# Performance work log

Measured on AMD Instinct MI355X. Metric: run time of the kernel, lower is better.

## Reference

```python
"""Hybrid bidirectional encoder layer (Hymba-style parallel head groups) applied to two request batches with shared weights.

Inputs : x_prompt (BATCH, SEQ, D_MODEL), x_sample (DEC_BATCH, DEC_SEQ, D_MODEL), plus all layer weights.
Outputs: (y_prompt (BATCH, SEQ, D_MODEL), y_sample (DEC_BATCH, DEC_SEQ, D_MODEL)).

Per layer: h = RMSNorm(x); one combined input projection whose columns are split into
  [S5 input u | MLA query latent | MLA kv latent | MLA shared rotary key];
  head group A: bidirectional S5 diagonal complex SSM (groups of 16 channels, 64-dim state each) + GLU;
  head group B: multi-head latent attention with decoupled rotary key, dense bidirectional;
  each group output RMS-normalised, concatenated, one output projection, residual add;
  then RMSNorm -> gated MLP with centred depthwise conv (width 3) -> residual add.
Final RMSNorm.
"""
import math
import jax
import jax.numpy as jnp
from jax import lax


D_MODEL = 4096
BATCH = 2
SEQ = 8192
DEPTH = 1
DEC_BATCH = 2
DEC_SEQ = 4096

MIX_WIDTH = D_MODEL
SSM_WIDTH = MIX_WIDTH // 2
SSM_GROUP = 16
SSM_GROUPS = SSM_WIDTH // SSM_GROUP
SSM_STATE = 64
ATTN_WIDTH = MIX_WIDTH - SSM_WIDTH
V_HEAD_DIM = 128
N_HEADS = ATTN_WIDTH // V_HEAD_DIM
QK_NOPE_DIM = 128
QK_ROPE_DIM = 64
Q_LORA_RANK = 896
KV_LORA_RANK = 512
IN_COLS = SSM_WIDTH + Q_LORA_RANK + KV_LORA_RANK + QK_ROPE_DIM
D_FF = 11008
CONV_WIDTH = 3
Q_BLOCK = 128
ROPE_THETA = 10000.0
EPS = 1e-6


def rms_norm(x, g):
    xf = x.astype(jnp.float32)
    xf = xf * lax.rsqrt(jnp.mean(xf * xf, axis=-1, keepdims=True) + EPS)
    return (xf * g.astype(jnp.float32)).astype(x.dtype)


def rope_tables(length):
    inv = 1.0 / (ROPE_THETA ** (jnp.arange(0, QK_ROPE_DIM, 2, dtype=jnp.float32) / QK_ROPE_DIM))
    ang = jnp.arange(length, dtype=jnp.float32)[:, None] * inv[None, :]
    return jnp.cos(ang)[:, None, :], jnp.sin(ang)[:, None, :]


def apply_rope(x, cos, sin):
    xf = x.astype(jnp.float32)
    half = QK_ROPE_DIM // 2
    x1, x2 = xf[..., :half], xf[..., half:]
    return jnp.concatenate([x1 * cos - x2 * sin, x2 * cos + x1 * sin], axis=-1).astype(x.dtype)


def _ssm_combine(earlier, later):
    a_i, b_i = earlier
    a_j, b_j = later
    return a_j * a_i, a_j * b_i + b_j


def s5_mixer(u, a_re, a_im, b_re, b_im, c_re, c_im, log_dt, d_skip, glu_w):
    bsz, length, _ = u.shape
    uf = u.astype(jnp.float32).reshape(bsz, length, SSM_GROUPS, SSM_GROUP)
    lam = lax.complex(a_re.astype(jnp.float32), a_im.astype(jnp.float32))
    dt = jnp.exp(log_dt.astype(jnp.float32))[..., None]
    abar = jnp.exp(lam * dt)
    bmat = lax.complex(b_re.astype(jnp.float32), b_im.astype(jnp.float32))
    bbar = ((abar - 1.0) / lam)[..., None] * bmat
    cmat = lax.complex(c_re.astype(jnp.float32), c_im.astype(jnp.float32))
    uc = uf.astype(jnp.complex64)
    y = d_skip.astype(jnp.float32) * uf
    for direction in range(2):
        bu = jnp.einsum('blgh,gph->blgp', uc, bbar[direction])
        a_el = jnp.broadcast_to(abar[direction], bu.shape)
        _, states = lax.associative_scan(_ssm_combine, (a_el, bu), reverse=(direction == 1), axis=1)
        y = y + jnp.real(jnp.einsum('blgp,ghp->blgh', states, cmat[direction]))
    y = y.reshape(bsz, length, SSM_WIDTH).astype(u.dtype)
    g = jax.nn.gelu(y)
    return g * jax.nn.sigmoid(g @ glu_w)


def mla_mixer(q_lat, kv_lat, k_rope_raw, q_norm_g, w_q_up, kv_norm_g, w_kv_up):
    bsz, length, _ = q_lat.shape
    q = (rms_norm(q_lat, q_norm_g) @ w_q_up).reshape(bsz, length, N_HEADS, QK_NOPE_DIM + QK_ROPE_DIM)
    kv = (rms_norm(kv_lat, kv_norm_g) @ w_kv_up).reshape(bsz, length, N_HEADS, QK_NOPE_DIM + V_HEAD_DIM)
    cos, sin = rope_tables(length)
    q_nope = q[..., :QK_NOPE_DIM]
    q_rope = apply_rope(q[..., QK_NOPE_DIM:], cos, sin)
    k_nope = kv[..., :QK_NOPE_DIM]
    v = kv[..., QK_NOPE_DIM:]
    k_rope = apply_rope(k_rope_raw[:, :, None, :], cos, sin)[:, :, 0, :]
    qb = min(Q_BLOCK, length)
    nb = length // qb
    qn_blocks = q_nope.reshape(bsz, nb, qb, N_HEADS, QK_NOPE_DIM).swapaxes(0, 1)
    qr_blocks = q_rope.reshape(bsz, nb, qb, N_HEADS, QK_ROPE_DIM).swapaxes(0, 1)
    scale = (QK_NOPE_DIM + QK_ROPE_DIM) ** -0.5

    def attend(blk):
        qn, qr = blk
        s = jnp.einsum('bqhd,bkhd->bhqk', qn, k_nope) + jnp.einsum('bqhr,bkr->bhqk', qr, k_rope)
        p = jax.nn.softmax(s.astype(jnp.float32) * scale, axis=-1).astype(v.dtype)
        return jnp.einsum('bhqk,bkhd->bqhd', p, v)

    out = lax.map(attend, (qn_blocks, qr_blocks))
    return out.swapaxes(0, 1).reshape(bsz, length, ATTN_WIDTH)


def conv_ffn(h, w_up, w_gate, conv_w, conv_b, w_down):
    up = h @ w_up
    pad = jnp.pad(up, ((0, 0), (1, 1), (0, 0)))
    up = pad[:, :-2] * conv_w[0] + pad[:, 1:-1] * conv_w[1] + pad[:, 2:] * conv_w[2] + conv_b
    return (jax.nn.silu(up) * (h @ w_gate)) @ w_down


def encode(x, w_in, norm_mix_g, ssm_a_re, ssm_a_im, ssm_b_re, ssm_b_im, ssm_c_re, ssm_c_im,
           ssm_log_dt, ssm_d, ssm_glu_w, q_norm_g, w_q_up, kv_norm_g, w_kv_up, ssm_out_norm_g,
           attn_out_norm_g, w_out, norm_ffn_g, w_ffn_up, w_ffn_gate, ffn_conv_w, ffn_conv_b,
           w_ffn_down, norm_final_g):
    o1 = SSM_WIDTH
    o2 = o1 + Q_LORA_RANK
    o3 = o2 + KV_LORA_RANK
    for l in range(DEPTH):
        h = rms_norm(x, norm_mix_g[l])
        proj = h @ w_in[l]
        ssm_out = s5_mixer(proj[..., :o1], ssm_a_re[l], ssm_a_im[l], ssm_b_re[l], ssm_b_im[l],
                           ssm_c_re[l], ssm_c_im[l], ssm_log_dt[l], ssm_d[l], ssm_glu_w[l])
        attn_out = mla_mixer(proj[..., o1:o2], proj[..., o2:o3], proj[..., o3:],
                             q_norm_g[l], w_q_up[l], kv_norm_g[l], w_kv_up[l])
        merged = jnp.concatenate([rms_norm(ssm_out, ssm_out_norm_g[l]),
                                  rms_norm(attn_out, attn_out_norm_g[l])], axis=-1)
        x = x + merged @ w_out[l]
        x = x + conv_ffn(rms_norm(x, norm_ffn_g[l]), w_ffn_up[l], w_ffn_gate[l],
                         ffn_conv_w[l], ffn_conv_b[l], w_ffn_down[l])
    return rms_norm(x, norm_final_g)


def setup_inputs(seed: int = 0) -> dict:
    key = jax.random.key(seed)
    ks = jax.random.split(key, 32)
    f32 = jnp.float32

    def nrm(k, shape, scale):
        return jax.random.normal(k, shape, f32) * scale

    def gain(k, shape):
        return 1.0 + 0.02 * jax.random.normal(k, shape, f32)

    a_re = -0.5 + 0.01 * jax.random.normal(ks[4], (DEPTH, 2, SSM_GROUPS, SSM_STATE), f32)
    a_im = math.pi * jnp.arange(SSM_STATE, dtype=f32) + 0.01 * jax.random.normal(ks[5], (DEPTH, 2, SSM_GROUPS, SSM_STATE), f32)
    log_dt = jax.random.uniform(ks[10], (DEPTH, 2, SSM_GROUPS), f32, math.log(0.001), math.log(0.1))
    return {
        'x_prompt': jax.random.normal(ks[0], (BATCH, SEQ, D_MODEL), f32),
        'x_sample': jax.random.normal(ks[1], (DEC_BATCH, DEC_SEQ, D_MODEL), f32),
        'w_in': nrm(ks[2], (DEPTH, D_MODEL, IN_COLS), D_MODEL ** -0.5),
        'norm_mix_g': gain(ks[3], (DEPTH, D_MODEL)),
        'ssm_a_re': a_re,
        'ssm_a_im': a_im,
        'ssm_b_re': nrm(ks[6], (DEPTH, 2, SSM_GROUPS, SSM_STATE, SSM_GROUP), (2 * SSM_GROUP) ** -0.5),
        'ssm_b_im': nrm(ks[7], (DEPTH, 2, SSM_GROUPS, SSM_STATE, SSM_GROUP), (2 * SSM_GROUP) ** -0.5),
        'ssm_c_re': nrm(ks[8], (DEPTH, 2, SSM_GROUPS, SSM_GROUP, SSM_STATE), (2 * SSM_STATE) ** -0.5),
        'ssm_c_im': nrm(ks[9], (DEPTH, 2, SSM_GROUPS, SSM_GROUP, SSM_STATE), (2 * SSM_STATE) ** -0.5),
        'ssm_log_dt': log_dt,
        'ssm_d': nrm(ks[11], (DEPTH, SSM_GROUPS, SSM_GROUP), 1.0),
        'ssm_glu_w': nrm(ks[12], (DEPTH, SSM_WIDTH, SSM_WIDTH), SSM_WIDTH ** -0.5),
        'q_norm_g': gain(ks[13], (DEPTH, Q_LORA_RANK)),
        'w_q_up': nrm(ks[14], (DEPTH, Q_LORA_RANK, N_HEADS * (QK_NOPE_DIM + QK_ROPE_DIM)), Q_LORA_RANK ** -0.5),
        'kv_norm_g': gain(ks[15], (DEPTH, KV_LORA_RANK)),
        'w_kv_up': nrm(ks[16], (DEPTH, KV_LORA_RANK, N_HEADS * (QK_NOPE_DIM + V_HEAD_DIM)), KV_LORA_RANK ** -0.5),
        'ssm_out_norm_g': gain(ks[17], (DEPTH, SSM_WIDTH)),
        'attn_out_norm_g': gain(ks[18], (DEPTH, ATTN_WIDTH)),
        'w_out': nrm(ks[19], (DEPTH, MIX_WIDTH, D_MODEL), MIX_WIDTH ** -0.5),
        'norm_ffn_g': gain(ks[20], (DEPTH, D_MODEL)),
        'w_ffn_up': nrm(ks[21], (DEPTH, D_MODEL, D_FF), D_MODEL ** -0.5),
        'w_ffn_gate': nrm(ks[22], (DEPTH, D_MODEL, D_FF), D_MODEL ** -0.5),
        'ffn_conv_w': nrm(ks[23], (DEPTH, CONV_WIDTH, D_FF), CONV_WIDTH ** -0.5),
        'ffn_conv_b': nrm(ks[24], (DEPTH, D_FF), 0.02),
        'w_ffn_down': nrm(ks[25], (DEPTH, D_FF, D_MODEL), D_FF ** -0.5),
        'norm_final_g': gain(ks[26], (D_MODEL,)),
    }


def reference(x_prompt, x_sample, w_in, norm_mix_g, ssm_a_re, ssm_a_im, ssm_b_re, ssm_b_im,
              ssm_c_re, ssm_c_im, ssm_log_dt, ssm_d, ssm_glu_w, q_norm_g, w_q_up, kv_norm_g,
              w_kv_up, ssm_out_norm_g, attn_out_norm_g, w_out, norm_ffn_g, w_ffn_up, w_ffn_gate,
              ffn_conv_w, ffn_conv_b, w_ffn_down, norm_final_g):
    y_prompt = encode(x_prompt, w_in, norm_mix_g, ssm_a_re, ssm_a_im, ssm_b_re, ssm_b_im, ssm_c_re,
                      ssm_c_im, ssm_log_dt, ssm_d, ssm_glu_w, q_norm_g, w_q_up, kv_norm_g, w_kv_up,
                      ssm_out_norm_g, attn_out_norm_g, w_out, norm_ffn_g, w_ffn_up, w_ffn_gate,
                      ffn_conv_w, ffn_conv_b, w_ffn_down, norm_final_g)
    y_sample = encode(x_sample, w_in, norm_mix_g, ssm_a_re, ssm_a_im, ssm_b_re, ssm_b_im, ssm_c_re,
                      ssm_c_im, ssm_log_dt, ssm_d, ssm_glu_w, q_norm_g, w_q_up, kv_norm_g, w_kv_up,
                      ssm_out_norm_g, attn_out_norm_g, w_out, norm_ffn_g, w_ffn_up, w_ffn_gate,
                      ffn_conv_w, ffn_conv_b, w_ffn_down, norm_final_g)
    return (y_prompt, y_sample)
```

## Files before the change

### kernel.hip

```cpp
#include <hip/hip_runtime.h>
#include <hip/hip_bf16.h>
#include <cstdio>
#include <cstdint>

namespace pg8 {
#define PG8_LAS __attribute__((address_space(3)))
typedef unsigned short bf16_t;
typedef short bf16x8 __attribute__((ext_vector_type(8)));
typedef float f32x4 __attribute__((ext_vector_type(4)));
typedef float f32x2 __attribute__((ext_vector_type(2)));
typedef unsigned u32x4 __attribute__((ext_vector_type(4)));
typedef unsigned u32x2 __attribute__((ext_vector_type(2)));
constexpr int BM = 256, BK = 64, HALF = 128, HTB = HALF * BK * 2  , STAGE_BYTES = 8 * HTB, NXCD = 8, WGM = 8;

__host__ __device__ __forceinline__ int lds_byte(int r, int c) { const int st = (r >> 4) * 2 + (c >> 5), rr = r & 15, cc = c & 31, ob = rr * 64 + cc * 2; return st * 1024 + (ob ^ (((ob >> 9) & 1) << 5)); }
__host__ __device__ __forceinline__ void stage_rc(int b, int& R, int& C) { const int st = b / 1024, sb = b % 1024, swz = sb ^ (((sb >> 9) & 1) << 5); R = (st >> 1) * 16 + swz / 64; C = (st & 1) * 32 + (swz % 64) / 2; }
__host__ __device__ __forceinline__ int perm32(int rho) { const int n = rho >> 4, i = rho & 15; return 8 * (i >> 2) + 4 * n + (i & 3); }

struct Unit { int pm, pn; };
struct Gemm { const bf16_t* A; const bf16_t* Bt; int lda, ldb, K; };

struct StaticOrder {
    int nM, nN, nwg, G, c;
    __host__ __device__ void init(int M, int N, int G_, int c_) { nM = M / BM; nN = N / BM; nwg = nM * nN; G = G_; c = c_; }
    __host__ __device__ bool next(int i, Unit& u) const {
        const long L = (long)i * G + c; if (L >= nwg) return false;
        int wgid = (int)L; { const int q = nwg / NXCD, r = nwg % NXCD, xcd = wgid % NXCD, off = wgid / NXCD; wgid = (xcd < r ? xcd * (q + 1) : r * (q + 1) + (xcd - r) * q) + off; }
        const int nig = WGM * nN, gid = wgid / nig, fm = gid * WGM, gsz = (nM - fm) < WGM ? (nM - fm) : WGM;
        u.pm = fm + ((wgid % nig) % gsz); u.pn = (wgid % nig) / gsz; return true;
    }
};
struct ZeroOrder { int n, G, c; __host__ __device__ bool next(int i, Unit& u) const { const long L = (long)i * G + c; if (L >= n) return false; u.pm = 0; u.pn = 0; return true; } };
struct GroupOrder {
    int n, per, G, c;
    __host__ __device__ bool next(int i, Unit& u) const { const long L = (long)i * G + c; if (L >= n) return false; u.pm = (int)L; u.pn = (int)L / per; return true; }
};

__device__ __forceinline__ unsigned cvt_pk_bf16(float lo, float hi) { unsigned r; asm volatile("v_cvt_pk_bf16_f32 %0, %1, %2" : "=v"(r) : "v"(lo), "v"(hi)); return r; }
__device__ __forceinline__ u32x4 pack8(const f32x4 a, const f32x4 b) { u32x4 w; w.x = cvt_pk_bf16(a[0], a[1]); w.y = cvt_pk_bf16(a[2], a[3]); w.z = cvt_pk_bf16(b[0], b[1]); w.w = cvt_pk_bf16(b[2], b[3]); return w; }

template <class Epi, class Sched>
__device__ __forceinline__ void gemm_phase(PG8_LAS unsigned char* lds, const Gemm g, const Sched& S, const Epi& E) {
    int tid_l = threadIdx.x; asm volatile("" : "+v"(tid_l));
    const int tid = tid_l, wid = __builtin_amdgcn_readfirstlane(tid >> 6), lane = tid & 63, wr = wid >> 2, wc = wid & 3, fr = lane & 15, fq = lane >> 4;
    const int K = g.K, nt = K / BK;
    unsigned voffA[2], voffB[2];
#pragma unroll
    for (int i = 0; i < 2; ++i) { int R, C; stage_rc(tid * 16 + i * 8192, R, C); const int Rb = Epi::PERM ? ((R & ~31) + perm32(R & 31)) : R;
        voffA[i] = (unsigned)(R * g.lda + C) * 2u; voffB[i] = (unsigned)(Rb * g.ldb + C) * 2u; }
    asm volatile("" : "+v"(voffA[0]), "+v"(voffA[1]), "+v"(voffB[0]), "+v"(voffB[1]));
    const size_t kstep = (size_t)(BK * 2);
    const size_t hstepA = (size_t)HALF * g.lda * 2, hstepB = (size_t)HALF * g.ldb * 2;
    const size_t tstepA = 2 * hstepA, tstepB = 2 * hstepB;
    const unsigned ldsw = (unsigned)wid * 1024u;
    const int aoff = lds_byte(wr * 64 + fr, fq * 8), boff = lds_byte(wc * 32 + fr, fq * 8);
#define PG8_SA(b, h) (((b) * 2 + (h)) * HTB)
#define PG8_SB(b, h) ((4 + (b) * 2 + (h)) * HTB)
#define PG8_STAGE(bufoff, gbase, voff) do { _Pragma("unroll") for (int _i = 0; _i < 2; ++_i) \
        __builtin_amdgcn_global_load_lds((const unsigned*)((const char*)(gbase) + (voff)[_i]), (PG8_LAS unsigned*)(lds + (bufoff) + ldsw + _i * 8192), 16, 0, 0); } while (0)
#define PG8_LDA(dst, b, h) do { _Pragma("unroll") for (int m = 0; m < 4; ++m) _Pragma("unroll") for (int k = 0; k < 2; ++k) dst[m][k] = *(const PG8_LAS bf16x8*)(lds + PG8_SA(b, h) + aoff + m * 2048 + k * 1024); } while (0)
#define PG8_LDB(dst, b, h) do { _Pragma("unroll") for (int n = 0; n < 2; ++n) _Pragma("unroll") for (int k = 0; k < 2; ++k) dst[n][k] = *(const PG8_LAS bf16x8*)(lds + PG8_SB(b, h) + boff + n * 2048 + k * 1024); } while (0)
#define PG8_MMA(ai, bj, At, Bt) do { __builtin_amdgcn_s_setprio(1); _Pragma("unroll") for (int m = 0; m < 4; ++m) _Pragma("unroll") for (int n = 0; n < 2; ++n) _Pragma("unroll") for (int k = 0; k < 2; ++k) \
        acc[ai][bj][m][n] = __builtin_amdgcn_mfma_f32_16x16x32_bf16(Bt[n][k], At[m][k], acc[ai][bj][m][n], 0, 0, 0); __builtin_amdgcn_s_setprio(0); } while (0)
#define PG8_WAIT_V(n) asm volatile("s_waitcnt vmcnt(" #n ")" ::: "memory")
#define PG8_WAIT_L(n) asm volatile("s_waitcnt lgkmcnt(" #n ")" ::: "memory")
#define PG8_BAR __builtin_amdgcn_s_barrier()
#define PG8_SCHED __builtin_amdgcn_sched_barrier(0)
    Unit cur, nxt; int ui = 0;
    if (!S.next(0, cur)) return;
    f32x4 acc[2][2][4][2];
#pragma unroll
    for (int a = 0; a < 2; ++a)
#pragma unroll
        for (int b = 0; b < 2; ++b)
#pragma unroll
            for (int m = 0; m < 4; ++m)
#pragma unroll
                for (int n = 0; n < 2; ++n) acc[a][b][m][n] = (f32x4){0.f, 0.f, 0.f, 0.f};
    bf16x8 At[4][2], B0[2][2], B1[2][2];
    const char* cA = (const char*)g.A + (size_t)cur.pm * tstepA; const char* cB = (const char*)g.Bt + (size_t)cur.pn * tstepB;
    PG8_STAGE(PG8_SB(0, 0), cB, voffB); PG8_STAGE(PG8_SB(0, 1), cB + hstepB, voffB); PG8_STAGE(PG8_SA(0, 0), cA, voffA); PG8_STAGE(PG8_SA(0, 1), cA + hstepA, voffA);
    if (wr == 1) PG8_BAR;
    PG8_WAIT_V(2); PG8_BAR;
    PG8_STAGE(PG8_SB(1, 0), cB + kstep, voffB); PG8_STAGE(PG8_SA(1, 0), cA + kstep, voffA); PG8_STAGE(PG8_SB(1, 1), cB + hstepB + kstep, voffB);
    PG8_WAIT_V(6); PG8_BAR;
    for (;;) {
        const bool has_next = S.next(ui + 1, nxt);
        const char* nA = has_next ? (const char*)g.A + (size_t)nxt.pm * tstepA : cA; const char* nB = has_next ? (const char*)g.Bt + (size_t)nxt.pn * tstepB : cB;
#pragma unroll 1
        for (int t = 0; t < nt; t += 2) {
            const bool last = (t == nt - 2);
            if constexpr (Epi::MIDK) { if (t == (nt >> 1)) E.midk(acc, cur, wr, fr); }
            const char* a1 = cA + (size_t)(t + 1) * kstep;
            const char* a2 = last ? nA : cA + (size_t)(t + 2) * kstep; const char* b2 = last ? nB : cB + (size_t)(t + 2) * kstep;
            const char* a3 = a2 + kstep; const char* b3 = b2 + kstep;
            PG8_LDB(B0, 0, 0); PG8_LDB(B1, 0, 1); PG8_SCHED; PG8_LDA(At, 0, 0); PG8_STAGE(PG8_SA(1, 1), a1 + hstepA, voffA);
            PG8_WAIT_V(8); PG8_WAIT_L(0); PG8_BAR; PG8_MMA(0, 0, At, B0); PG8_MMA(0, 1, At, B1); PG8_BAR; PG8_SCHED;
            PG8_LDA(At, 0, 1); PG8_STAGE(PG8_SB(0, 0), b2, voffB); PG8_STAGE(PG8_SB(0, 1), b2 + hstepB, voffB); PG8_STAGE(PG8_SA(0, 0), a2, voffA);
            PG8_WAIT_V(8); PG8_WAIT_L(0); PG8_BAR; PG8_MMA(1, 0, At, B0); PG8_MMA(1, 1, At, B1); PG8_BAR; PG8_SCHED;
            PG8_LDB(B0, 1, 0); PG8_LDB(B1, 1, 1); PG8_SCHED; PG8_LDA(At, 1, 0); PG8_STAGE(PG8_SA(0, 1), a2 + hstepA, voffA);
            PG8_WAIT_V(8); PG8_WAIT_L(0); PG8_BAR; PG8_MMA(0, 0, At, B0); PG8_MMA(0, 1, At, B1); PG8_BAR; PG8_SCHED;
            PG8_LDA(At, 1, 1); PG8_STAGE(PG8_SB(1, 0), b3, voffB); PG8_STAGE(PG8_SB(1, 1), b3 + hstepB, voffB); PG8_STAGE(PG8_SA(1, 0), a3, voffA);
            PG8_WAIT_V(8); PG8_WAIT_L(0); PG8_BAR; PG8_MMA(1, 0, At, B0); PG8_MMA(1, 1, At, B1); PG8_BAR; PG8_SCHED;
        }
        if (wr == 0) PG8_BAR;
        E(acc, cur, wr, wc, fr, fq);
        if (!has_next) break;
#pragma unroll
        for (int a = 0; a < 2; ++a)
#pragma unroll
            for (int b = 0; b < 2; ++b)
#pragma unroll
                for (int m = 0; m < 4; ++m)
#pragma unroll
                    for (int n = 0; n < 2; ++n) acc[a][b][m][n] = (f32x4){0.f, 0.f, 0.f, 0.f};
        cur = nxt; cA = nA; cB = nB; ++ui;
        if (wr == 1) PG8_BAR;
    }
    PG8_WAIT_V(0);
    PG8_BAR;
#undef PG8_SA
#undef PG8_SB
#undef PG8_STAGE
#undef PG8_LDA
#undef PG8_LDB
#undef PG8_MMA
#undef PG8_WAIT_V
#undef PG8_WAIT_L
#undef PG8_BAR
#undef PG8_SCHED
}
}

constexpr int T = 24576, DM = 4096, DFF = 11008;
constexpr int NCHUNK = T / 16;
constexpr int QLAT = 896, KVLAT = 512, QW = 3072, KVW = 4096, MIXW = 2048;
constexpr float EPS = 1e-6f;
__device__ __forceinline__ int pos_of(int r) { return r < 16384 ? (r & 8191) : (r & 4095); }
__device__ __forceinline__ int len_of(int r) { return r < 16384 ? 8192 : 4096; }

typedef unsigned short bf16;
#define GAS __attribute__((address_space(1)))
#define LAS __attribute__((address_space(3)))
typedef unsigned v4u __attribute__((ext_vector_type(4)));
typedef unsigned v2u __attribute__((ext_vector_type(2)));
typedef float f32x4 __attribute__((ext_vector_type(4)));
typedef float f32x2 __attribute__((ext_vector_type(2)));
typedef short bf16x8 __attribute__((ext_vector_type(8)));

__device__ __forceinline__ unsigned f2bf(float f) { unsigned u = __builtin_bit_cast(unsigned, f); return (u + 0x7fffu + ((u >> 16) & 1u)) >> 16; }
__device__ __forceinline__ unsigned pk2(float lo, float hi) { return f2bf(lo) | (f2bf(hi) << 16); }
__device__ __forceinline__ float bf2f(unsigned short b) { return __builtin_bit_cast(float, (unsigned)b << 16); }
__device__ __forceinline__ float bflo(unsigned w) { return __builtin_bit_cast(float, w << 16); }
__device__ __forceinline__ float bfhi(unsigned w) { return __builtin_bit_cast(float, w & 0xffff0000u); }
__device__ __forceinline__ float sigmoidf_fast(float x) { return __builtin_amdgcn_rcpf(1.0f + __builtin_amdgcn_exp2f(-1.4426950408889634f * x)); }
__device__ __forceinline__ float gelu_tanh(float y) { const float in = 1.5957691216057308f * (y + 0.044715f * y * y * y); return y * sigmoidf_fast(in); }

namespace pg8 {
#define EPI_ROWS const int row0 = u.pm * 256 + wr * 64 + fr
__device__ __forceinline__ float sq8(const f32x4 a, const f32x4 b) { return (a[0] * a[0] + a[1] * a[1]) + (a[2] * a[2] + a[3] * a[3]) + (b[0] * b[0] + b[1] * b[1]) + (b[2] * b[2] + b[3] * b[3]); }
__device__ __forceinline__ float red_fq(float s) { s += __shfl_xor(s, 16); s += __shfl_xor(s, 32); return s; }

__device__ __forceinline__ f32x4 rope4(const f32x4 v, const f32x4 cs) { f32x4 o; o[0] = v[0] * cs[0] - v[1] * cs[1]; o[1] = v[1] * cs[0] + v[0] * cs[1]; o[2] = v[2] * cs[2] - v[3] * cs[3]; o[3] = v[3] * cs[2] + v[2] * cs[3]; return o; }

#define LAUNDER(p) asm volatile("" : "+v"(p))
struct EpiNull { static constexpr bool PERM = true, MIDK = false;
    __device__ __forceinline__ void midk(f32x4 (&)[2][2][4][2], const Unit&, int, int) const {}
    __device__ __forceinline__ void operator()(const f32x4 (&acc)[2][2][4][2], const Unit& u, int wr, int wc, int fr, int fq) const {
#pragma unroll
        for (int ai = 0; ai < 2; ++ai)
#pragma unroll
            for (int bj = 0; bj < 2; ++bj)
                asm volatile("" :: "v"(acc[ai][bj][0][0]), "v"(acc[ai][bj][0][1]), "v"(acc[ai][bj][1][0]), "v"(acc[ai][bj][1][1]), "v"(acc[ai][bj][2][0]), "v"(acc[ai][bj][2][1]), "v"(acc[ai][bj][3][0]), "v"(acc[ai][bj][3][1]));
    } };
struct EpiWin {
    static constexpr bool PERM = true, MIDK = false;
    const float* rstd_x; bf16_t* X; bf16_t* qlat; bf16_t* kvlat; bf16_t* krope; float* stQ; float* stKV; const float* ropetab;
    __device__ __forceinline__ void midk(f32x4 (&)[2][2][4][2], const Unit&, int, int) const {}
    __device__ __forceinline__ void operator()(const f32x4 (&acc)[2][2][4][2], const Unit& u, int wr, int wc, int fr, int fq) const {
        EPI_ROWS; const int tile = u.pn;
        const GAS float* rsp = (const GAS float*)(rstd_x + row0); LAUNDER(rsp);
        if (tile < 8) {
            const int c0 = tile * 256 + wc * 32 + 8 * fq;
            GAS bf16_t* xp0 = (GAS bf16_t*)X + ((size_t)((c0 >> 4) * NCHUNK + (row0 >> 4)) * 512 + 256 + (row0 & 15) * 16 + (c0 & 15)); LAUNDER(xp0);
#pragma unroll
            for (int ai = 0; ai < 2; ++ai)
#pragma unroll
                for (int m = 0; m < 4; ++m) { const float rs = rsp[ai * 128 + m * 16];
#pragma unroll
                    for (int bj = 0; bj < 2; ++bj)
                        *(GAS u32x4*)(xp0 + ((size_t)(bj * 8) * NCHUNK + ai * 8 + m) * 512) = pack8(acc[ai][bj][m][0] * rs, acc[ai][bj][m][1] * rs); }
        } else if (tile < 14) {
            const bool isq = tile < 12; const int tl = isq ? tile - 8 : tile - 12; const int ld = isq ? QLAT : KVLAT;
            const int c0 = tl * 256 + wc * 32 + 8 * fq;
            GAS bf16_t* op = (GAS bf16_t*)(isq ? qlat : kvlat) + (size_t)row0 * ld + c0; GAS float* sp = (GAS float*)(isq ? stQ + (size_t)row0 * 16 : stKV + (size_t)row0 * 8) + tl * 4 + wc; LAUNDER(op); LAUNDER(sp);
#pragma unroll
            for (int ai = 0; ai < 2; ++ai)
#pragma unroll
                for (int m = 0; m < 4; ++m) { const float rs = rsp[ai * 128 + m * 16]; float ss = 0.f;
#pragma unroll
                    for (int bj = 0; bj < 2; ++bj) { const f32x4 v0 = acc[ai][bj][m][0] * rs, v1 = acc[ai][bj][m][1] * rs; ss += sq8(v0, v1);
                        if (c0 + bj * 128 < ld) *(GAS u32x4*)(op + (size_t)(ai * 128 + m * 16) * ld + bj * 128) = pack8(v0, v1); }
                    ss = red_fq(ss); if (fq == 0) sp[(size_t)(ai * 128 + m * 16) * (isq ? 16 : 8)] = ss; }
        } else {
            if (wc < 2) { const int c = wc * 32 + 8 * fq;
                GAS bf16_t* op = (GAS bf16_t*)krope + (size_t)row0 * 64 + c; LAUNDER(op);
#pragma unroll
                for (int ai = 0; ai < 2; ++ai)
#pragma unroll
                    for (int m = 0; m < 4; ++m) { const int row = row0 + ai * 128 + m * 16; const float rs = rsp[ai * 128 + m * 16]; const int pos = pos_of(row);
                        const f32x4 cs0 = *(const GAS f32x4*)((const GAS float*)ropetab + (size_t)pos * 64 + c), cs1 = *(const GAS f32x4*)((const GAS float*)ropetab + (size_t)pos * 64 + c + 4);
                        const f32x4 v0 = rope4(acc[ai][0][m][0] * rs, cs0), v1 = rope4(acc[ai][0][m][1] * rs, cs1);
                        *(GAS u32x4*)(op + (size_t)(ai * 128 + m * 16) * 64) = pack8(v0, v1); } }
        }
    }
};
struct EpiSsm1 {
    static constexpr bool PERM = true, MIDK = false;
    bf16_t* X;
    __device__ __forceinline__ void midk(f32x4 (&)[2][2][4][2], const Unit&, int, int) const {}
    __device__ __forceinline__ void operator()(const f32x4 (&acc)[2][2][4][2], const Unit& u, int wr, int wc, int fr, int fq) const {
        EPI_ROWS; GAS bf16_t* op = (GAS bf16_t*)X + (size_t)row0 * 512 + wc * 32 + 8 * fq; LAUNDER(op);
#pragma unroll
        for (int ai = 0; ai < 2; ++ai)
#pragma unroll
            for (int m = 0; m < 4; ++m)
#pragma unroll
                for (int bj = 0; bj < 2; ++bj) *(GAS u32x4*)(op + (size_t)(ai * 128 + m * 16) * 512 + bj * 128) = pack8(acc[ai][bj][m][0], acc[ai][bj][m][1]);
    }
};
struct EpiSsm2 {
    static constexpr bool PERM = true, MIDK = false;
    bf16_t* gact;
    __device__ __forceinline__ void midk(f32x4 (&)[2][2][4][2], const Unit&, int, int) const {}
    __device__ __forceinline__ void operator()(const f32x4 (&acc)[2][2][4][2], const Unit& u, int wr, int wc, int fr, int fq) const {
        EPI_ROWS; const int g = u.pn; const int c0 = wc * 32 + 8 * fq;
        GAS bf16_t* op = (GAS bf16_t*)gact + ((size_t)(row0 - g * NCHUNK) * 16 + (c0 >> 4)) * MIXW + g * 16 + (c0 & 15); LAUNDER(op);
#pragma unroll
        for (int ai = 0; ai < 2; ++ai)
#pragma unroll
            for (int m = 0; m < 4; ++m)
#pragma unroll
                for (int bj = 0; bj < 2; ++bj) { f32x4 v0 = acc[ai][bj][m][0], v1 = acc[ai][bj][m][1];
#pragma unroll
                    for (int e = 0; e < 4; ++e) { v0[e] = gelu_tanh(v0[e]); v1[e] = gelu_tanh(v1[e]); }
                    *(GAS u32x4*)(op + ((size_t)(ai * 128 + m * 16) * 16 + bj * 8) * MIXW) = pack8(v0, v1); }
    }
};
struct EpiQ {
    static constexpr bool PERM = true, MIDK = false;
    const float* rstd_q; bf16_t* q; const float* ropetab;
    __device__ __forceinline__ void midk(f32x4 (&)[2][2][4][2], const Unit&, int, int) const {}
    __device__ __forceinline__ void operator()(const f32x4 (&acc)[2][2][4][2], const Unit& u, int wr, int wc, int fr, int fq) const {
        EPI_ROWS; const GAS float* rsp = (const GAS float*)(rstd_q + row0); GAS bf16_t* op = (GAS bf16_t*)q + (size_t)row0 * QW + u.pn * 256 + wc * 32 + 8 * fq; LAUNDER(rsp); LAUNDER(op);
#pragma unroll
        for (int ai = 0; ai < 2; ++ai)
#pragma unroll
            for (int m = 0; m < 4; ++m) { const int row = row0 + ai * 128 + m * 16; const float rs = rsp[ai * 128 + m * 16]; const int pos = pos_of(row);
#pragma unroll
                for (int bj = 0; bj < 2; ++bj) { const int strip = 8 * u.pn + 4 * bj + wc, s6 = strip % 6;
                    f32x4 v0 = acc[ai][bj][m][0] * rs, v1 = acc[ai][bj][m][1] * rs;
                    if (s6 >= 4) { const int pc = (s6 - 4) * 32 + 8 * fq;
                        const f32x4 cs0 = *(const GAS f32x4*)((const GAS float*)ropetab + (size_t)pos * 64 + pc), cs1 = *(const GAS f32x4*)((const GAS float*)ropetab + (size_t)pos * 64 + pc + 4);
                        v0 = rope4(v0, cs0); v1 = rope4(v1, cs1); }
                    *(GAS u32x4*)(op + (size_t)(ai * 128 + m * 16) * QW + bj * 128) = pack8(v0, v1); } }
    }
};
struct EpiKV {
    static constexpr bool PERM = true, MIDK = false;
    const float* rstd_kv; bf16_t* kv;
    __device__ __forceinline__ void midk(f32x4 (&)[2][2][4][2], const Unit&, int, int) const {}
    __device__ __forceinline__ void operator()(const f32x4 (&acc)[2][2][4][2], const Unit& u, int wr, int wc, int fr, int fq) const {
        EPI_ROWS; const GAS float* rsp = (const GAS float*)(rstd_kv + row0); GAS bf16_t* op = (GAS bf16_t*)kv + (size_t)row0 * KVW + u.pn * 256 + wc * 32 + 8 * fq; LAUNDER(rsp); LAUNDER(op);
#pragma unroll
        for (int ai = 0; ai < 2; ++ai)
#pragma unroll
            for (int m = 0; m < 4; ++m) { const float rs = rsp[ai * 128 + m * 16];
#pragma unroll
                for (int bj = 0; bj < 2; ++bj) *(GAS u32x4*)(op + (size_t)(ai * 128 + m * 16) * KVW + bj * 128) = pack8(acc[ai][bj][m][0] * rs, acc[ai][bj][m][1] * rs); }
    }
};
struct EpiGlu {
    static constexpr bool PERM = true, MIDK = false;
    const bf16_t* gact; bf16_t* merged; float* stA;
    __device__ __forceinline__ void midk(f32x4 (&)[2][2][4][2], const Unit&, int, int) const {}
    __device__ __forceinline__ void operator()(const f32x4 (&acc)[2][2][4][2], const Unit& u, int wr, int wc, int fr, int fq) const {
        EPI_ROWS; const int c0 = u.pn * 256 + wc * 32 + 8 * fq;
        const GAS bf16_t* gp = (const GAS bf16_t*)gact + (size_t)row0 * MIXW + c0; GAS bf16_t* op = (GAS bf16_t*)merged + (size_t)row0 * DM + c0; GAS float* sp = (GAS float*)stA + (size_t)row0 * 32 + u.pn * 4 + wc; LAUNDER(gp); LAUNDER(op); LAUNDER(sp);
#pragma unroll
        for (int ai = 0; ai < 2; ++ai)
#pragma unroll
            for (int m = 0; m < 4; ++m) { float ss = 0.f;
#pragma unroll
                for (int bj = 0; bj < 2; ++bj) {
                    const u32x4 gw = *(const GAS u32x4*)(gp + (size_t)(ai * 128 + m * 16) * MIXW + bj * 128);
                    f32x4 v0, v1; const f32x4 a0 = acc[ai][bj][m][0], a1 = acc[ai][bj][m][1];
                    v0[0] = bflo(gw.x) * sigmoidf_fast(a0[0]); v0[1] = bfhi(gw.x) * sigmoidf_fast(a0[1]); v0[2] = bflo(gw.y) * sigmoidf_fast(a0[2]); v0[3] = bfhi(gw.y) * sigmoidf_fast(a0[3]);
                    v1[0] = bflo(gw.z) * sigmoidf_fast(a1[0]); v1[1] = bfhi(gw.z) * sigmoidf_fast(a1[1]); v1[2] = bflo(gw.w) * sigmoidf_fast(a1[2]); v1[3] = bfhi(gw.w) * sigmoidf_fast(a1[3]);
                    ss += sq8(v0, v1);
                    *(GAS u32x4*)(op + (size_t)(ai * 128 + m * 16) * DM + bj * 128) = pack8(v0, v1); }
                ss = red_fq(ss); if (fq == 0) sp[(size_t)(ai * 128 + m * 16) * 32] = ss; }
    }
};
struct EpiWout {
    static constexpr bool PERM = true, MIDK = true;
    const float* xp; const float* xs; const float* r2; const float* ratio; bf16_t* x1b; float* stA;
    __device__ __forceinline__ void midk(f32x4 (&acc)[2][2][4][2], const Unit& u, int wr, int fr) const {
        EPI_ROWS; const GAS float* rp = (const GAS float*)(ratio + row0); LAUNDER(rp);
#pragma unroll
        for (int ai = 0; ai < 2; ++ai)
#pragma unroll
            for (int m = 0; m < 4; ++m) { const float rt = rp[ai * 128 + m * 16];
#pragma unroll
                for (int bj = 0; bj < 2; ++bj)
#pragma unroll
                    for (int n = 0; n < 2; ++n) acc[ai][bj][m][n] *= rt; }
    }
    __device__ __forceinline__ void operator()(const f32x4 (&acc)[2][2][4][2], const Unit& u, int wr, int wc, int fr, int fq) const {
        EPI_ROWS; const int c0 = u.pn * 256 + wc * 32 + 8 * fq; const int rowt = u.pm * 256;
        const GAS float* xin = (const GAS float*)(rowt < 16384 ? xp + (size_t)row0 * DM : xs + (size_t)(row0 - 16384) * DM) + c0;
        const GAS float* rsp = (const GAS float*)(r2 + row0); GAS bf16_t* bo = (GAS bf16_t*)x1b + (size_t)row0 * DM + c0; GAS float* sp = (GAS float*)stA + (size_t)row0 * 64 + u.pn * 4 + wc;
        LAUNDER(xin); LAUNDER(rsp); LAUNDER(bo); LAUNDER(sp);
#pragma unroll
        for (int ai = 0; ai < 2; ++ai)
#pragma unroll
            for (int m = 0; m < 4; ++m) { const float rs = rsp[ai * 128 + m * 16]; float ss = 0.f; const size_t ro = (size_t)(ai * 128 + m * 16) * DM;
#pragma unroll
                for (int bj = 0; bj < 2; ++bj) {
                    const f32x4 v0 = *(const GAS f32x4*)(xin + ro + bj * 128) + acc[ai][bj][m][0] * rs, v1 = *(const GAS f32x4*)(xin + ro + bj * 128 + 4) + acc[ai][bj][m][1] * rs;
                    ss += sq8(v0, v1);
                    *(GAS u32x4*)(bo + ro + bj * 128) = pack8(v0, v1); }
                ss = red_fq(ss); if (fq == 0) sp[(size_t)(ai * 128 + m * 16) * 64] = ss; }
    }
};
__device__ __forceinline__ float dpp_ror1(float v) { return __builtin_bit_cast(float, __builtin_amdgcn_update_dpp(0, __builtin_bit_cast(int, v), 0x121, 0xf, 0xf, false)); }
__device__ __forceinline__ float dpp_rol1(float v) { return __builtin_bit_cast(float, __builtin_amdgcn_update_dpp(0, __builtin_bit_cast(int, v), 0x12f, 0xf, 0xf, false)); }
struct EpiFfnA {
    static constexpr bool PERM = true, MIDK = false;
    const float* rstd; int row_base; bf16_t* act; bf16_t* halo_up; bf16_t* halo_gate; const float* cw; const float* cb;
    __device__ __forceinline__ void midk(f32x4 (&)[2][2][4][2], const Unit&, int, int) const {}
    __device__ __forceinline__ void operator()(const f32x4 (&acc)[2][2][4][2], const Unit& u, int wr, int wc, int fr, int fq) const {
        EPI_ROWS; const int f0 = u.pn * 128 + wc * 32 + 8 * fq;
        const GAS float* rsp = (const GAS float*)(rstd + row_base + row0); GAS bf16_t* actp = (GAS bf16_t*)act + (size_t)row0 * DFF + f0;
        const int strip0 = u.pm * 4 + wr;
        GAS bf16_t* hup_p = (GAS bf16_t*)halo_up + (size_t)strip0 * 4 * DFF + f0; GAS bf16_t* hg_p = (GAS bf16_t*)halo_gate + (size_t)strip0 * 2 * DFF + f0;
        const GAS float* cwp = (const GAS float*)(cw + f0); const GAS float* cbp = (const GAS float*)(cb + f0);
        asm volatile("" : "+v"(rsp), "+v"(actp), "+v"(hup_p), "+v"(hg_p), "+v"(cwp), "+v"(cbp));
#pragma unroll
        for (int ai = 0; ai < 2; ++ai) {
            float rs[4];
#pragma unroll
            for (int m = 0; m < 4; ++m) rs[m] = rsp[ai * 128 + m * 16];
#pragma unroll
            for (int n = 0; n < 2; ++n) {
                const f32x4 w0 = *(const GAS f32x4*)(cwp + 4 * n), w1 = *(const GAS f32x4*)(cwp + DFF + 4 * n), w2 = *(const GAS f32x4*)(cwp + 2 * DFF + 4 * n), wb = *(const GAS f32x4*)(cbp + 4 * n);
                f32x4 res[4], Uu[4];
#pragma unroll
                for (int e = 0; e < 4; ++e) {
                    float U[4], R[4], L[4];
#pragma unroll
                    for (int m = 0; m < 4; ++m) { U[m] = acc[ai][0][m][n][e] * rs[m]; R[m] = dpp_ror1(U[m]); L[m] = dpp_rol1(U[m]); Uu[m][e] = U[m]; }
#pragma unroll
                    for (int m = 0; m < 4; ++m) {
                        const float prev = (fr == 0) ? R[m > 0 ? m - 1 : 0] : R[m];
                        const float next = (fr == 15) ? L[m < 3 ? m + 1 : 3] : L[m];
                        const float cv = w0[e] * prev + w1[e] * U[m] + w2[e] * next + wb[e];
                        res[m][e] = cv * sigmoidf_fast(cv) * (acc[ai][1][m][n][e] * rs[m]);
                    }
                }
#pragma unroll
                for (int m = 0; m < 4; ++m) {
                    const bool edge = (m == 0 && fr == 0) || (m == 3 && fr == 15);
                    if (!edge) { u32x2 w; w.x = cvt_pk_bf16(res[m][0], res[m][1]); w.y = cvt_pk_bf16(res[m][2], res[m][3]); *(GAS u32x2*)(actp + (size_t)(ai * 128 + m * 16) * DFF + 4 * n) = w; }
                    if (m == 0 || m == 3) {
                        const int hs = (m == 0) ? (fr == 0 ? 0 : (fr == 1 ? 1 : -1)) : (fr == 14 ? 2 : (fr == 15 ? 3 : -1));
                        if (hs >= 0) { u32x2 w; w.x = cvt_pk_bf16(Uu[m][0], Uu[m][1]); w.y = cvt_pk_bf16(Uu[m][2], Uu[m][3]);
                            *(GAS u32x2*)(hup_p + ((size_t)(ai * 2) * 4 + hs) * DFF + 4 * n) = w;
                            if (hs == 0 || hs == 3) { const f32x4 gv = acc[ai][1][m][n] * rs[m]; u32x2 wg; wg.x = cvt_pk_bf16(gv[0], gv[1]); wg.y = cvt_pk_bf16(gv[2], gv[3]);
                                *(GAS u32x2*)(hg_p + ((size_t)(ai * 2) * 2 + (hs == 3 ? 1 : 0)) * DFF + 4 * n) = wg; } }
                    }
                }
            }
        }
    }
};
struct EpiDown {
    static constexpr bool PERM = true, MIDK = false;
    bf16_t* xb; int row_base; float* stA;
    __device__ __forceinline__ void midk(f32x4 (&)[2][2][4][2], const Unit&, int, int) const {}
    __device__ __forceinline__ void operator()(const f32x4 (&acc)[2][2][4][2], const Unit& u, int wr, int wc, int fr, int fq) const {
        EPI_ROWS; GAS bf16_t* xo = (GAS bf16_t*)xb + (size_t)(row_base + row0) * DM + u.pn * 256 + wc * 32 + 8 * fq; GAS float* sp = (GAS float*)stA + (size_t)(row_base + row0) * 64 + u.pn * 4 + wc; LAUNDER(xo); LAUNDER(sp);
#pragma unroll
        for (int ai = 0; ai < 2; ++ai)
#pragma unroll
            for (int m = 0; m < 4; ++m) { float ss = 0.f; const size_t ro = (size_t)(ai * 128 + m * 16) * DM;
#pragma unroll
                for (int bj = 0; bj < 2; ++bj) { GAS bf16_t* p = xo + ro + bj * 128; const u32x4 w = *(const GAS u32x4*)p; const f32x4 a0 = acc[ai][bj][m][0], a1 = acc[ai][bj][m][1];
                    f32x4 v0, v1; v0[0] = bflo(w.x) + a0[0]; v0[1] = bfhi(w.x) + a0[1]; v0[2] = bflo(w.y) + a0[2]; v0[3] = bfhi(w.y) + a0[3];
                    v1[0] = bflo(w.z) + a1[0]; v1[1] = bfhi(w.z) + a1[1]; v1[2] = bflo(w.w) + a1[2]; v1[3] = bfhi(w.w) + a1[3];
                    ss += sq8(v0, v1); *(GAS u32x4*)p = pack8(v0, v1); }
                ss = red_fq(ss); if (fq == 0) sp[(size_t)(ai * 128 + m * 16) * 64] = ss; }
    }
};
#undef EPI_ROWS
}

namespace attn {
using s16x4  = __attribute__((ext_vector_type(4))) short;
using f32x16 = __attribute__((ext_vector_type(16))) float;
using u32x4  = __attribute__((ext_vector_type(4))) unsigned;
constexpr int NW = 8, QBLK = 32, KVBLK = 64;
constexpr float SCALE = 0.07216878364870322f;
constexpr float THR = 8.f;
constexpr int LDQ = 3072, LDK = 4096, LDR = 64, LDO = 4096;
constexpr int SHM_V = KVBLK * 128 * 2, SHM_K = KVBLK * 128 * 2, SHM_R = KVBLK * 64 * 2;
constexpr int OFF_V = 0, OFF_K = 2 * SHM_V, OFF_R = OFF_K + 2 * SHM_K, OFF_WS = OFF_R + 2 * SHM_R, OFF_QR = OFF_WS + NW * 64 * 4, SHM_ATTN = OFF_QR + NW * 4096;
#define KSWZ(row, colB) ((row) * 256 + ((colB) ^ (((row) & 7) << 4)))
#define RSWZ(row, ch) ((row) * 128 + ((((ch) ^ (((row) >> 1) & 7))) << 4))
#define SBAR() __builtin_amdgcn_sched_barrier(0)
__device__ __forceinline__ int crow(int r, int hi) { return (r & 3) + 8 * (r >> 2) + 4 * hi; }
__device__ __forceinline__ unsigned cvtpk(float lo, float hi) { unsigned r; asm volatile("v_cvt_pk_bf16_f32 %0, %1, %2" : "=v"(r) : "v"(lo), "v"(hi)); return r; }

__device__ __forceinline__ void partialSM(f32x16& p0, f32x16& p1, float& m_reg, float& mn, float& alpha) {
  constexpr float C = SCALE * 1.4426950408889634f;
  float pmax = p0[0];
#pragma unroll
  for (int r = 1; r < 16; ++r) pmax = fmaxf(pmax, p0[r]);
#pragma unroll
  for (int r = 0; r < 16; ++r) pmax = fmaxf(pmax, p1[r]);
  { auto rr = __builtin_amdgcn_permlane32_swap(__float_as_uint(pmax), __float_as_uint(pmax), false, false);
    pmax = fmaxf(__uint_as_float(rr[0]), __uint_as_float(rr[1])); }
  if (__builtin_expect(__all(pmax - m_reg <= THR / SCALE), 1)) { mn = m_reg; alpha = 1.f; }
  else { mn = fmaxf(m_reg, pmax); alpha = __builtin_amdgcn_exp2f((m_reg - mn) * C); m_reg = mn; }
  float mnC = -mn * C;
#pragma unroll
  for (int r = 0; r < 16; ++r) p0[r] = fmaf(p0[r], C, mnC);
#pragma unroll
  for (int r = 0; r < 16; ++r) p1[r] = fmaf(p1[r], C, mnC);
#pragma unroll
  for (int r = 0; r < 16; ++r) p0[r] = __builtin_amdgcn_exp2f(p0[r]);
}
__device__ __forceinline__ void finishSM(f32x16& p0, f32x16& p1, float alpha, float& l_reg, bf16x8& pa0, bf16x8& pa1, bf16x8& pa2, bf16x8& pa3) {
#pragma unroll
  for (int r = 0; r < 16; ++r) p1[r] = __builtin_amdgcn_exp2f(p1[r]);
  float ps = 0;
#pragma unroll
  for (int r = 0; r < 16; ++r) ps += p0[r];
#pragma unroll
  for (int r = 0; r < 16; ++r) ps += p1[r];
  { auto rr = __builtin_amdgcn_permlane32_swap(__float_as_uint(ps), __float_as_uint(ps), false, false);
    ps = __uint_as_float(rr[0]) + __uint_as_float(rr[1]); }
  l_reg = l_reg * alpha + ps;
#define PK4(P, BASE, OUT) do { unsigned a0 = cvtpk(P[BASE + 0], P[BASE + 1]), a1 = cvtpk(P[BASE + 2], P[BASE + 3]);   \
    unsigned b0 = cvtpk(P[BASE + 4], P[BASE + 5]), b1 = cvtpk(P[BASE + 6], P[BASE + 7]);                              \
    auto r0 = __builtin_amdgcn_permlane32_swap(a0, b0, false, false); auto r1 = __builtin_amdgcn_permlane32_swap(a1, b1, false, false); \
    u32x4 w = {r0[0], r1[0], r0[1], r1[1]}; OUT = *reinterpret_cast<bf16x8*>(&w); } while (0)
  PK4(p0, 0, pa0); PK4(p0, 8, pa1); PK4(p1, 0, pa2); PK4(p1, 8, pa3);
#undef PK4
}
__device__ __forceinline__ void qkt(f32x16& p0, f32x16& p1, const char* Ks, const char* Rs, const bf16x8* qr, const char* qrl, int r32, int hi) {
  p0 = f32x16{}; p1 = f32x16{};
#pragma unroll
  for (int g4 = 0; g4 < 2; ++g4) {
#pragma unroll
    for (int dd = 0; dd < 4; ++dd) { const int d0 = g4 * 4 + dd; const int cb = (d0 * 16 + hi * 8) * 2;
      bf16x8 b0 = *reinterpret_cast<const bf16x8*>(Ks + KSWZ(r32, cb));
      bf16x8 b1 = *reinterpret_cast<const bf16x8*>(Ks + KSWZ(32 + r32, cb));
      p0 = __builtin_amdgcn_mfma_f32_32x32x16_bf16(b0, qr[d0], p0, 0, 0, 0);
      p1 = __builtin_amdgcn_mfma_f32_32x32x16_bf16(b1, qr[d0], p1, 0, 0, 0); }
    SBAR();
  }
#pragma unroll
  for (int d0 = 0; d0 < 4; ++d0) { const int ch = d0 * 2 + hi;
    bf16x8 b0 = *reinterpret_cast<const bf16x8*>(Rs + RSWZ(r32, ch));
    bf16x8 b1 = *reinterpret_cast<const bf16x8*>(Rs + RSWZ(32 + r32, ch));
    const bf16x8 qf = *reinterpret_cast<const bf16x8*>(qrl + d0 * 1024);
    p0 = __builtin_amdgcn_mfma_f32_32x32x16_bf16(b0, qf, p0, 0, 0, 0);
    p1 = __builtin_amdgcn_mfma_f32_32x32x16_bf16(b1, qf, p1, 0, 0, 0); }
}
__device__ __forceinline__ int v_st(int k, int c) { const int kk = (k & ~0xC) | ((k & 4) << 1) | ((k & 8) >> 1); return ((kk >> 3) * 4 + (c >> 5)) * 512 + ((kk & 7) * 32 + (c & 31)) * 2; }
__device__ __forceinline__ int v_rd_base(int lane) { return ((lane & 3) << 3) | (((lane >> 2) & 3) << 6) | (((lane >> 4) & 1) << 5) | (((lane >> 5) & 1) << 8); }
constexpr int v_rd_off(int d0, int ks, int half) { return d0 * 512 + ks * 4096 + half * 2048; }
template <int OFF> __device__ __forceinline__ s16x4 tr_read(int vb) {
  s16x4 r; asm volatile("ds_read_b64_tr_b16 %0, %1 offset:%2" : "=&v"(r) : "v"(vb), "i"(OFF) : "memory"); return r;
}
template <int D0> __device__ __forceinline__ void pv_one(f32x16& od, int vb, bf16x8 pa0, bf16x8 pa1, bf16x8 pa2, bf16x8 pa3) {
  const s16x4 l0 = tr_read<v_rd_off(D0, 0, 0)>(vb), h0 = tr_read<v_rd_off(D0, 0, 1)>(vb), l1 = tr_read<v_rd_off(D0, 1, 0)>(vb), h1 = tr_read<v_rd_off(D0, 1, 1)>(vb);
  const s16x4 l2 = tr_read<v_rd_off(D0, 2, 0)>(vb), h2 = tr_read<v_rd_off(D0, 2, 1)>(vb), l3 = tr_read<v_rd_off(D0, 3, 0)>(vb), h3 = tr_read<v_rd_off(D0, 3, 1)>(vb);
  asm volatile("s_waitcnt lgkmcnt(0)" ::: "memory"); SBAR();
#define PK(L, H) (bf16x8){L[0], L[1], L[2], L[3], H[0], H[1], H[2], H[3]}
  od = __builtin_amdgcn_mfma_f32_32x32x16_bf16(pa0, PK(l0, h0), od, 0, 0, 0);
  od = __builtin_amdgcn_mfma_f32_32x32x16_bf16(pa1, PK(l1, h1), od, 0, 0, 0);
  od = __builtin_amdgcn_mfma_f32_32x32x16_bf16(pa2, PK(l2, h2), od, 0, 0, 0);
  od = __builtin_amdgcn_mfma_f32_32x32x16_bf16(pa3, PK(l3, h3), od, 0, 0, 0);
#undef PK
}
__device__ __forceinline__ void pv_d0(f32x16* o, int vb, bf16x8 pa0, bf16x8 pa1, bf16x8 pa2, bf16x8 pa3) {
  pv_one<0>(o[0], vb, pa0, pa1, pa2, pa3); pv_one<1>(o[1], vb, pa0, pa1, pa2, pa3); pv_one<2>(o[2], vb, pa0, pa1, pa2, pa3); pv_one<3>(o[3], vb, pa0, pa1, pa2, pa3);
}

__device__ __forceinline__ void attn_unit(const bf16* __restrict__ Qb, const bf16* __restrict__ Kh, const bf16* __restrict__ Vh, const bf16* __restrict__ Rh,
                                          bf16* __restrict__ Ob, float* __restrict__ st, int seq, char* lds) {
  int tid_l = threadIdx.x; asm volatile("" : "+v"(tid_l));
  const int tid = tid_l, wid = tid >> 6, lane = tid & 63, r32 = lane & 31, hi = lane >> 5;
  char* V_lds = lds + OFF_V; char* K_lds = lds + OFF_K; char* R_lds = lds + OFF_R;
  float* ws = (float*)(lds + OFF_WS) + wid * 64; float* li_l = ws; float* al_l = ws + 32;
  float m_reg = -1e30f, l_reg = 0; f32x16 o[4] = {}; bf16x8 qr[8];
  const bf16* Qw = Qb + (long)(wid * QBLK + r32) * LDQ + hi * 8;
#pragma unroll
  for (int d0 = 0; d0 < 8; ++d0) qr[d0] = *reinterpret_cast<const bf16x8*>(Qw + d0 * 16);
  char* qrl = lds + OFF_QR + wid * 4096 + lane * 16;
#pragma unroll
  for (int d0 = 0; d0 < 4; ++d0) *reinterpret_cast<bf16x8*>(qrl + d0 * 1024) = *reinterpret_cast<const bf16x8*>(Qw + (8 + d0) * 16);
  const int sr = tid >> 4, sc = (tid & 15) * 8, vst0 = v_st(sr, sc), vst1 = v_st(32 + sr, sc);
  const int rr_ = tid >> 3, rch = tid & 7, rst = RSWZ(rr_, rch);
  const int vb0 = (int)(uintptr_t)V_lds + v_rd_base(lane);
  struct { bf16x8 vs0, vs1, ks0, ks1, rs0; } sr_[1];
#define SLOAD(i, k0) do { sr_[i].vs0 = *reinterpret_cast<const bf16x8*>(&Vh[(long)((k0) + sr) * LDK + sc]); sr_[i].vs1 = *reinterpret_cast<const bf16x8*>(&Vh[(long)((k0) + 32 + sr) * LDK + sc]); \
    sr_[i].ks0 = *reinterpret_cast<const bf16x8*>(&Kh[(long)((k0) + sr) * LDK + sc]); sr_[i].ks1 = *reinterpret_cast<const bf16x8*>(&Kh[(long)((k0) + 32 + sr) * LDK + sc]); \
    sr_[i].rs0 = *reinterpret_cast<const bf16x8*>(&Rh[(long)((k0) + rr_) * LDR + rch * 8]); } while (0)
#define SWRITE(b, i) do { *(bf16x8*)(V_lds + (b) * SHM_V + vst0) = sr_[i].vs0;          \
    *(bf16x8*)(V_lds + (b) * SHM_V + vst1) = sr_[i].vs1; int kc = sc * 2;               \
    *(bf16x8*)(K_lds + (b) * SHM_K + KSWZ(sr, kc)) = sr_[i].ks0;                       \
    *(bf16x8*)(K_lds + (b) * SHM_K + KSWZ(32 + sr, kc)) = sr_[i].ks1;                  \
    *(bf16x8*)(R_lds + (b) * SHM_R + rst) = sr_[i].rs0; } while (0)
#define SWAIT() asm volatile("s_waitcnt vmcnt(0)" ::: "memory")
#define RESC(a) do { if (__any((a) < 1.f)) { if (hi == 0) al_l[r32] = (a); asm volatile("s_waitcnt lgkmcnt(0)" ::: "memory"); \
    _Pragma("unroll") for (int d = 0; d < 4; ++d) _Pragma("unroll") for (int r = 0; r < 16; ++r) o[d][r] *= al_l[crow(r, hi)]; } } while (0)
  f32x16 pA0, pA1, pB0, pB1; float mnA, mnB, alA, alB; bf16x8 pa0, pa1, pa2, pa3; const int NT = seq / KVBLK;
  SLOAD(0, 0); asm volatile("s_waitcnt vmcnt(0)" ::: "memory"); SWRITE(0, 0); __syncthreads();
  qkt(pA0, pA1, K_lds, R_lds, qr, qrl, r32, hi); partialSM(pA0, pA1, m_reg, mnA, alA);
  SLOAD(0, KVBLK);
  SWAIT(); SWRITE(1, 0); __syncthreads();
#pragma unroll 1
  for (int j = 1; j + 1 < NT; j += 2) {
    SBAR(); qkt(pB0, pB1, K_lds + SHM_K, R_lds + SHM_R, qr, qrl, r32, hi);
    finishSM(pA0, pA1, alA, l_reg, pa0, pa1, pa2, pa3); SBAR();
    SLOAD(0, (j + 1) * KVBLK); SBAR();
    pv_d0(o, vb0, pa0, pa1, pa2, pa3); partialSM(pB0, pB1, m_reg, mnB, alB);
    __syncthreads(); SWAIT(); SWRITE(0, 0);
    RESC(alB); __syncthreads();
    SBAR(); qkt(pA0, pA1, K_lds, R_lds, qr, qrl, r32, hi);
    finishSM(pB0, pB1, alB, l_reg, pa0, pa1, pa2, pa3); SBAR();
    SLOAD(0, (j + 2) * KVBLK); SBAR();
    pv_d0(o, vb0 + SHM_V, pa0, pa1, pa2, pa3); partialSM(pA0, pA1, m_reg, mnA, alA);
    __syncthreads(); SWAIT(); SWRITE(1, 0);
    RESC(alA); __syncthreads();
  }
  SBAR(); qkt(pB0, pB1, K_lds + SHM_K, R_lds + SHM_R, qr, qrl, r32, hi);
  finishSM(pA0, pA1, alA, l_reg, pa0, pa1, pa2, pa3); SBAR();
  pv_d0(o, vb0, pa0, pa1, pa2, pa3); partialSM(pB0, pB1, m_reg, mnB, alB);
  __syncthreads(); RESC(alB);
  finishSM(pB0, pB1, alB, l_reg, pa0, pa1, pa2, pa3); SBAR();
  pv_d0(o, vb0 + SHM_V, pa0, pa1, pa2, pa3);
  if (hi == 0) li_l[r32] = l_reg; asm volatile("s_waitcnt lgkmcnt(0)" ::: "memory");
  GAS bf16* Ow = (GAS bf16*)Ob + (long)(wid * QBLK + 4 * hi) * LDO + r32; GAS float* stw = (GAS float*)st + (long)(wid * QBLK + 4 * hi) * 16;
  asm volatile("" : "+v"(Ow), "+v"(stw));
#pragma unroll
  for (int r = 0; r < 16; ++r) { const int ro = (r & 3) + 8 * (r >> 2); const float rl = __builtin_amdgcn_rcpf(li_l[ro + 4 * hi]); float ss = 0.f;
#pragma unroll
    for (int d0 = 0; d0 < 4; ++d0) { const float v = o[d0][r] * rl; ss += v * v; Ow[(long)ro * LDO + d0 * 32] = (bf16)f2bf(v); }
    ss += __shfl_xor(ss, 1); ss += __shfl_xor(ss, 2); ss += __shfl_xor(ss, 4); ss += __shfl_xor(ss, 8); ss += __shfl_xor(ss, 16);
    if (r32 == 0) stw[ro * 16] = ss; }
#undef SLOAD
#undef SWRITE
#undef SWAIT
#undef RESC
}
#undef KSWZ
#undef RSWZ
#undef SBAR
}

constexpr size_t MiB = 1u << 20;
constexpr size_t WS_CTL = 0, CTL_ZERO_BYTES = 1 * MiB;
constexpr size_t WS_RSTDX = 1 * MiB, WS_RSTDQ = WS_RSTDX + 98304, WS_RSTDKV = WS_RSTDQ + 98304, WS_R2 = WS_RSTDKV + 98304, WS_RATIO = WS_R2 + 98304, WS_RSTDX1 = WS_RATIO + 98304;
constexpr size_t WS_STA = 2 * MiB;
constexpr size_t WS_STB = 8 * MiB;
constexpr size_t WS_STQ = 10 * MiB;
constexpr size_t WS_STKV = 12 * MiB;
constexpr size_t WS_ROPE = 13 * MiB;
constexpr size_t WS_WIN = 16 * MiB;
constexpr size_t WS_WGLU = 46 * MiB;
constexpr size_t WS_WQ = 54 * MiB;
constexpr size_t WS_WKV = 60 * MiB;
constexpr size_t WS_WOUT = 64 * MiB;
constexpr size_t WS_WUG = 96 * MiB;
constexpr size_t WS_WDN = 268 * MiB;
constexpr size_t WS_W1T = 354 * MiB;
constexpr size_t WS_W2T = 370 * MiB;
constexpr size_t WS_A = 402 * MiB;
constexpr size_t WS_B = 594 * MiB;
constexpr size_t WS_QLAT = 786 * MiB, WS_KVLAT = 828 * MiB, WS_KROPE = 852 * MiB;
constexpr size_t WS_GACT = 856 * MiB;
constexpr size_t WS_HUP = 952 * MiB, WS_HGATE = 964 * MiB, WS_END = 970 * MiB;
static_assert(WS_HUP + (size_t)128 * 4 * DFF * 2 <= WS_HGATE && WS_HGATE + (size_t)128 * 2 * DFF * 2 <= WS_END, "halo");
constexpr size_t OUT_X = 0, OUT_KV = 192 * MiB;
constexpr int CW_BAR = 4096;

constexpr int NWAVES = 8;
constexpr int RING_BYTES = 131072, LDSCTL_OFF = RING_BYTES, MISC_OFF = LDSCTL_OFF + 320, LDS_BYTES = 147456;

typedef GAS unsigned gu32;
#define RLX_AGENT __ATOMIC_RELAXED, __HIP_MEMORY_SCOPE_AGENT
#define LDS_WAIT() asm volatile("s_waitcnt lgkmcnt(0)" ::: "memory")

#define XB_TMO      128
#define XB_XCNT(j)  (256  + 64 * (j))
#define XB_XSUB(j)  (1280 + 64 * (j))
#define XB_XGEN(j)  (2304 + 64 * (j))
#define XB_TOP      3328
#define XB_TOPGEN   3392
#define XCD_BAR_WORDS 3456
#define XB_SPIN_CAP (1u << 18)
__device__ __forceinline__ unsigned xb_ld(unsigned* p)              { return __hip_atomic_load(p, __ATOMIC_RELAXED, __HIP_MEMORY_SCOPE_AGENT); }
__device__ __forceinline__ unsigned xb_add(unsigned* p, unsigned v) { return __hip_atomic_fetch_add(p, v, __ATOMIC_RELAXED, __HIP_MEMORY_SCOPE_AGENT); }
__device__ __forceinline__ unsigned xb_xcc_id() { return (unsigned)__builtin_amdgcn_s_getreg((3 << 11) | 20) & 0xFu; }
#define XB_SPIN(cond, bar) do { unsigned _sp = 0; while (cond) { __builtin_amdgcn_s_sleep(1); \
    if ((++_sp & 255u) == 0u) { if (xb_ld(&(bar)[XB_TMO])) break; if (_sp > XB_SPIN_CAP) { atomicAdd(&(bar)[XB_TMO], 1u); break; } } } } while (0)
struct XcdBarrier { unsigned* bar; unsigned x; volatile LAS unsigned* st; };
__device__ __forceinline__ XcdBarrier xcd_barrier_post(unsigned* bar, volatile LAS unsigned* st) {
    XcdBarrier b; b.bar = bar; b.x = xb_xcc_id(); b.st = st;
    if (threadIdx.x == 0) (void)xb_add(&bar[XB_XCNT(b.x)], 1u);
    return b;
}
__device__ __forceinline__ void xcd_barrier_complete(unsigned* bar, unsigned x, unsigned& nloc, unsigned& nx) {
    const unsigned G = gridDim.x * gridDim.y * gridDim.z;
    unsigned sum, cnt, mine, sp = 0u;
    for (;;) {
        sum = 0u; cnt = 0u; mine = 0u;
#pragma unroll
        for (unsigned j = 0; j < 16; ++j) { const unsigned c = xb_ld(&bar[XB_XCNT(j)]); sum += c; cnt += (c > 0u) ? 1u : 0u; mine = (j == x) ? c : mine; }
        if (sum == G) break;
        __builtin_amdgcn_s_sleep(1);
        if ((++sp & 255u) == 0u) { if (xb_ld(&bar[XB_TMO])) break; if (sp > XB_SPIN_CAP) { atomicAdd(&bar[XB_TMO], 1u); break; } }
    }
    nloc = mine > 0u ? mine : 1u; nx = cnt > 0u ? cnt : 1u;
}
__device__ __forceinline__ void xcd_barrier(const XcdBarrier& b) {
    asm volatile("s_waitcnt vmcnt(0)" ::: "memory");
    __syncthreads();
    if (threadIdx.x == 0) {
        unsigned* bar = b.bar;
        __builtin_amdgcn_s_waitcnt(0);
        unsigned nloc = b.st[0], nx = b.st[1];
        if (nloc == 0u) { xcd_barrier_complete(bar, b.x, nloc, nx); b.st[0] = nloc; b.st[1] = nx; }
        const unsigned old = xb_add(&bar[XB_XSUB(b.x)], 1u);
        const unsigned gen = old / nloc;
        if (old + 1u == (gen + 1u) * nloc) {
            __builtin_amdgcn_fence(__ATOMIC_RELEASE, "agent");
            asm volatile("s_waitcnt vmcnt(0)" ::: "memory");
            const unsigned og = xb_add(&bar[XB_TOP], 1u);
            const unsigned tg = og / nx;
            if (og + 1u == (tg + 1u) * nx) xb_add(&bar[XB_TOPGEN], 1u);
            else XB_SPIN(xb_ld(&bar[XB_TOPGEN]) == tg, bar);
            __builtin_amdgcn_fence(__ATOMIC_ACQUIRE, "agent");
            xb_add(&bar[XB_XGEN(b.x)], 1u);
            asm volatile("s_waitcnt vmcnt(0)" ::: "memory");
        } else {
            XB_SPIN(xb_ld(&bar[XB_XGEN(b.x)]) == gen, bar);
            __builtin_amdgcn_fence(__ATOMIC_ACQUIRE, "agent");
            asm volatile("s_waitcnt vmcnt(0)" ::: "memory");
        }
    }
    __syncthreads();
}

__device__ __forceinline__ float wave_sum(float v) {
#pragma unroll
    for (int o = 1; o < 64; o <<= 1) v += __shfl_xor(v, o);
    return v;
}
template <class RowMap>
__device__ __forceinline__ void transpose_item(const float* W, int K, int N, bf16* WT, const float* g1, const float* g2, int ksplit, RowMap rm, LAS float* scr, int item, int lane) {
    const int nblk = N / 64, kb = item / nblk, nb = item % nblk, k0 = 64 * kb, n0 = 64 * nb;
    f32x2 wv[32];
    const GAS f32x2* wp = (const GAS f32x2*)((const GAS float*)W + (size_t)(k0 + (lane >> 5)) * N + n0) + (lane & 31);
#pragma unroll
    for (int i = 0; i < 32; ++i) wv[i] = *(const GAS f32x2*)((const GAS float*)wp + (size_t)(2 * i) * N);
    float gn[32];
#pragma unroll
    for (int i = 0; i < 32; ++i) { const int k = k0 + 2 * i + (lane >> 5); gn[i] = g1 ? (k < ksplit ? g1[k] : g2[k - ksplit]) : 1.0f; }
    const int c = lane & 7;
#pragma unroll
    for (int sub = 0; sub < 2; ++sub) {
#pragma unroll
        for (int i = 0; i < 32; ++i) { const int kk = 2 * i + (lane >> 5); scr[kk * 33 + (lane & 31)] = (sub ? wv[i].y : wv[i].x) * gn[i]; }
        LDS_WAIT(); asm volatile("" ::: "memory");
#pragma unroll
        for (int j = 0; j < 4; ++j) { const int nl = (lane >> 3) + 8 * j; const LAS float* s = scr + (8 * c) * 33 + nl;
            v4u o; o.x = pg8::cvt_pk_bf16(s[0 * 33], s[1 * 33]); o.y = pg8::cvt_pk_bf16(s[2 * 33], s[3 * 33]); o.z = pg8::cvt_pk_bf16(s[4 * 33], s[5 * 33]); o.w = pg8::cvt_pk_bf16(s[6 * 33], s[7 * 33]);
            *(GAS v4u*)(WT + (size_t)rm(n0 + 2 * nl + sub) * K + k0 + 8 * c) = o; }
        LDS_WAIT(); asm volatile("" ::: "memory");
    }
}
struct RmId  { __device__ __forceinline__ int operator()(int n) const { return n; } };
struct RmWin { __device__ __forceinline__ int operator()(int n) const { if (n < 2944) return n; if (n < 3456) return n + 128; const int i = n - 3456; return 3584 + (i < 32 ? 2 * i : 2 * (i - 32) + 1); } };
struct RmQ   { __device__ __forceinline__ int operator()(int n) const { const int r = n % 192, hb = n - r; if (r < 128) return n; const int i = r - 128; return hb + 128 + (i < 32 ? 2 * i : 2 * (i - 32) + 1); } };
struct RmUp  { __device__ __forceinline__ int operator()(int n) const { return (n >> 7) * 256 + (n & 127); } };
struct RmGate{ __device__ __forceinline__ int operator()(int n) const { return (n >> 7) * 256 + 128 + (n & 127); } };

__device__ __forceinline__ void sincos_d(double a, double& s, double& c) {
    const double kd = __builtin_rint(a * 0.63661977236758134308); const long k = (long)kd;
    double r = __builtin_fma(-kd, 1.57079632679489655800e+00, a); r = __builtin_fma(-kd, 6.12323399573676603587e-17, r);
    const double r2 = r * r;
    double sp = 1.0 / 6227020800.0; sp = sp * r2 - 1.0 / 39916800.0; sp = sp * r2 + 1.0 / 362880.0; sp = sp * r2 - 1.0 / 5040.0; sp = sp * r2 + 1.0 / 120.0; sp = sp * r2 - 1.0 / 6.0; sp = sp * r2 * r + r;
    double cp = 1.0 / 479001600.0; cp = cp * r2 - 1.0 / 3628800.0; cp = cp * r2 + 1.0 / 40320.0; cp = cp * r2 - 1.0 / 720.0; cp = cp * r2 + 1.0 / 24.0; cp = cp * r2 - 0.5; cp = cp * r2 + 1.0;
    const int q = (int)(k & 3);
    s = (q == 0) ? sp : (q == 1) ? cp : (q == 2) ? -sp : -cp;
    c = (q == 0) ? cp : (q == 1) ? -sp : (q == 2) ? -cp : sp;
}

__device__ __forceinline__ void ssm_weights_group(int g, const float* a_re, const float* a_im, const float* b_re, const float* b_im, const float* c_re, const float* c_im,
                                                  const float* log_dt, const float* dskip, bf16* W1t, bf16* W2t, LAS float* L, int tid) {
    LAS float* PW = L;
    LAS float* BB = PW + 2 * 17 * 64 * 2;
    LAS float* CC = BB + 2 * 64 * 16 * 2;
    LAS float* KT = CC + 2 * 16 * 64 * 2;
    for (int i = tid; i < 2 * 17 * 64; i += 512) { const int d = i / (17 * 64), e = (i / 64) % 17, p = i & 63;
        const double dt = exp((double)log_dt[d * 128 + g]); const double are = a_re[(d * 128 + g) * 64 + p], aim = a_im[(d * 128 + g) * 64 + p];
        const double mag = exp((double)e * dt * are); double s, c; sincos_d((double)e * dt * aim, s, c);
        PW[i * 2] = (float)(mag * c); PW[i * 2 + 1] = (float)(mag * s); }
    for (int i = tid; i < 2 * 64 * 16; i += 512) { const int d = i / 1024, p = (i >> 4) & 63, h = i & 15;
        const double dt = exp((double)log_dt[d * 128 + g]); const double are = a_re[(d * 128 + g) * 64 + p], aim = a_im[(d * 128 + g) * 64 + p];
        const double x = dt * are, y = dt * aim; double sy, cy, sh, ch; sincos_d(y, sy, cy); sincos_d(0.5 * y, sh, ch);
        const double em1 = expm1(x); const double re1 = em1 * cy - 2.0 * sh * sh, im1 = (em1 + 1.0) * sy;
        const double den = are * are + aim * aim; const double qre = (re1 * are + im1 * aim) / den, qim = (im1 * are - re1 * aim) / den;
        const size_t bi = ((size_t)((d * 128 + g) * 64 + p)) * 16 + h; const double br = b_re[bi], bim = b_im[bi];
        BB[i * 2] = (float)(qre * br - qim * bim); BB[i * 2 + 1] = (float)(qre * bim + qim * br); }
    for (int i = tid; i < 2 * 16 * 64; i += 512) { const int d = i / 1024, h = (i >> 6) & 15, p = i & 63; const size_t ci = ((size_t)((d * 128 + g) * 16 + h)) * 64 + p;
        CC[i * 2] = c_re[ci]; CC[i * 2 + 1] = c_im[ci]; }
    __syncthreads();
    { const int d = tid >> 8, e = (tid >> 4) & 15, h = tid & 15; float acc[16];
#pragma unroll
        for (int q = 0; q < 16; ++q) acc[q] = 0.f;
        for (int p = 0; p < 64; ++p) { const float cr = CC[((d * 16 + h) * 64 + p) * 2], ci = CC[((d * 16 + h) * 64 + p) * 2 + 1];
            const float pr = PW[((d * 17 + e) * 64 + p) * 2], pi = PW[((d * 17 + e) * 64 + p) * 2 + 1];
            const float tr = cr * pr - ci * pi, ti = cr * pi + ci * pr; const LAS f32x4* bp = (const LAS f32x4*)(BB + ((d * 64 + p) * 16) * 2);
#pragma unroll
            for (int q = 0; q < 8; ++q) { const f32x4 b = bp[q]; acc[2 * q] += tr * b[0] - ti * b[1]; acc[2 * q + 1] += tr * b[2] - ti * b[3]; } }
#pragma unroll
        for (int q = 0; q < 16; ++q) KT[((d * 16 + e) * 16 + h) * 16 + q] = acc[q]; }
    __syncthreads();
    for (int i = tid; i < 256 * 32; i += 512) { const int n = i >> 5, k0 = (i & 31) * 8; const int d = n >> 7, im = (n >> 6) & 1, p = n & 63; const int s = k0 >> 4, h0 = k0 & 15, e = d ? s : 15 - s;
        const float pr = PW[((d * 17 + e) * 64 + p) * 2], pi = PW[((d * 17 + e) * 64 + p) * 2 + 1]; float v[8];
#pragma unroll
        for (int j = 0; j < 8; ++j) { const float br = BB[((d * 64 + p) * 16 + h0 + j) * 2], bi = BB[((d * 64 + p) * 16 + h0 + j) * 2 + 1]; v[j] = im ? (pr * bi + pi * br) : (pr * br - pi * bi); }
        v4u o; o.x = pk2(v[0], v[1]); o.y = pk2(v[2], v[3]); o.z = pk2(v[4], v[5]); o.w = pk2(v[6], v[7]);
        *(GAS v4u*)(W1t + ((size_t)(g * 256 + n)) * 256 + k0) = o; }
    for (int i = tid; i < 256 * 64; i += 512) { const int n = i >> 6, k0 = (i & 63) * 8; const int j = n >> 4, h = n & 15; float v[8];
        if (k0 < 256) { const int d = k0 >> 7, im = (k0 >> 6) & 1, p0 = k0 & 63, e = d ? 16 - j : j + 1;
#pragma unroll
            for (int q = 0; q < 8; ++q) { const int p = p0 + q; const float cr = CC[((d * 16 + h) * 64 + p) * 2], ci = CC[((d * 16 + h) * 64 + p) * 2 + 1];
                const float pr = PW[((d * 17 + e) * 64 + p) * 2], pi = PW[((d * 17 + e) * 64 + p) * 2 + 1]; v[q] = im ? -(cr * pi + ci * pr) : (cr * pr - ci * pi); }
        } else { const int s = (k0 - 256) >> 4, h0 = (k0 - 256) & 15;
#pragma unroll
            for (int q = 0; q < 8; ++q) { const int hh = h0 + q; float val = 0.f;
                if (s <= j) val += KT[((0 * 16 + (j - s)) * 16 + h) * 16 + hh];
                if (s >= j) val += KT[((1 * 16 + (s - j)) * 16 + h) * 16 + hh];
                if (s == j && h == hh) val += dskip[g * 16 + h];
                v[q] = val; } }
        v4u o; o.x = pk2(v[0], v[1]); o.y = pk2(v[2], v[3]); o.z = pk2(v[4], v[5]); o.w = pk2(v[6], v[7]);
        *(GAS v4u*)(W2t + ((size_t)(g * 256 + n)) * 512 + k0) = o; }
    __syncthreads();
}
#ifndef PROBE_ATTN
#define PROBE_ATTN 1
#endif
#ifndef PROBE_P0
#define PROBE_P0 1
#endif
#ifndef PROBE_P1
#define PROBE_P1 1
#endif
#ifndef PROBE_P7
#define PROBE_P7 1
#endif
#ifndef PROBE_FA
#define PROBE_FA 1
#endif

struct Args { const float* in[27]; float* out; unsigned char* ws; int ph_lo, ph_hi; };

__global__ void __launch_bounds__(NWAVES * 64, 2) enc_fwd(Args args) {
    extern __shared__ __attribute__((aligned(16))) unsigned char lds[];
    LAS unsigned char* ldsb = (LAS unsigned char*)lds;
    volatile LAS unsigned* MISC = (volatile LAS unsigned*)(ldsb + MISC_OFF);
    const int G = gridDim.x, bx = blockIdx.x; const int vcu = (G % 8 == 0) ? (bx % 8) * (G / 8) + bx / 8 : bx;
    const int NGW = G * NWAVES, NGT = G * NWAVES * 64;
    gu32* ctl = (gu32*)(args.ws + WS_CTL);
#define PHB unsigned char* wsl = args.ws; unsigned char* outl = (unsigned char*)args.out; asm volatile("" : "+s"(wsl), "+s"(outl)); \
    int tid = threadIdx.x; asm volatile("" : "+v"(tid)); const int lane = tid & 63, wave = __builtin_amdgcn_readfirstlane(tid >> 6); \
    const int gw = vcu * NWAVES + wave, gt = vcu * (NWAVES * 64) + tid; (void)lane; (void)gw; (void)gt; (void)wsl; (void)outl
#define x_p (args.in[0])
#define x_s (args.in[1])
#define rstd_x ((float*)(wsl + WS_RSTDX))
#define rstd_q ((float*)(wsl + WS_RSTDQ))
#define rstd_kv ((float*)(wsl + WS_RSTDKV))
#define r2v ((float*)(wsl + WS_R2))
#define ratio ((float*)(wsl + WS_RATIO))
#define rstd_x1 ((float*)(wsl + WS_RSTDX1))
#define stA ((float*)(wsl + WS_STA))
#define stB ((float*)(wsl + WS_STB))
#define stQ ((float*)(wsl + WS_STQ))
#define stKV ((float*)(wsl + WS_STKV))
#define ropetab ((float*)(wsl + WS_ROPE))
#define Wi ((bf16*)(wsl + WS_WIN))
#define Wglu ((bf16*)(wsl + WS_WGLU))
#define Wq ((bf16*)(wsl + WS_WQ))
#define Wkv ((bf16*)(wsl + WS_WKV))
#define Wout ((bf16*)(wsl + WS_WOUT))
#define Wug ((bf16*)(wsl + WS_WUG))
#define Wdn ((bf16*)(wsl + WS_WDN))
#define W1t ((bf16*)(wsl + WS_W1T))
#define W2t ((bf16*)(wsl + WS_W2T))
#define bufA ((bf16*)(wsl + WS_A))
#define bufB ((bf16*)(wsl + WS_B))
#define qlat ((bf16*)(wsl + WS_QLAT))
#define kvlat ((bf16*)(wsl + WS_KVLAT))
#define krope ((bf16*)(wsl + WS_KROPE))
#define gact ((bf16*)(wsl + WS_GACT))
#define hup ((bf16*)(wsl + WS_HUP))
#define hgate ((bf16*)(wsl + WS_HGATE))
#define X ((bf16*)(outl + OUT_X))
#define kvb ((bf16*)(outl + OUT_KV))
#define xoutf ((float*)outl)
    for (int u = threadIdx.x; u < (LDS_BYTES - LDSCTL_OFF) / 4; u += NWAVES * 64) ((LAS unsigned*)(ldsb + LDSCTL_OFF))[u] = 0u;
    __syncthreads();
    XcdBarrier bar = xcd_barrier_post((unsigned*)(ctl + CW_BAR), MISC + 8);
    const int lo = args.ph_lo, hi = args.ph_hi;
#ifndef PHMASK
#define PHMASK 0xfffffffu
#endif
#define IN(k) (((PHMASK >> ((k) < 9 ? (k) : ((k) >= 18 ? 12 : 9 + ((k) - 9) % 3))) & 1u) && lo <= (k) && (k) < hi)
#define SEAM(k) do { if (IN(k) && IN((k) + 1)) xcd_barrier(bar); } while (0)

#pragma unroll 1
    for (int rep = 0; rep < PROBE_P0; ++rep)
    if (IN(0)) {
        PHB;
        if (rep) __syncthreads();
        if (vcu < 128) ssm_weights_group(vcu, args.in[4], args.in[5], args.in[6], args.in[7], args.in[8], args.in[9], args.in[10], args.in[11], W1t, W2t, (LAS float*)ldsb, tid);
        LAS float* scr = (LAS float*)(ldsb + wave * 16384);
        constexpr int I_IN = 64 * 55, I_GLU = 32 * 32, I_Q = 14 * 48, I_KV = 8 * 64, I_OUT = 64 * 64, I_UP = 64 * 172, I_DN = 172 * 64;
        constexpr int NITEMS = I_IN + I_GLU + I_Q + I_KV + I_OUT + 2 * I_UP + I_DN;
        for (int it = gw; it < NITEMS; it += NGW) {
            int r = it;
            if (r < I_IN) { transpose_item(args.in[2], 4096, 3520, Wi, args.in[3], args.in[3], 4096, RmWin(), scr, r, lane); continue; } r -= I_IN;
            if (r < I_GLU) { transpose_item(args.in[12], 2048, 2048, Wglu, nullptr, nullptr, 0, RmId(), scr, r, lane); continue; } r -= I_GLU;
            if (r < I_Q) { transpose_item(args.in[14], 896, 3072, Wq, args.in[13], args.in[13], 896, RmQ(), scr, r, lane); continue; } r -= I_Q;
            if (r < I_KV) { transpose_item(args.in[16], 512, 4096, Wkv, args.in[15], args.in[15], 512, RmId(), scr, r, lane); continue; } r -= I_KV;
            if (r < I_OUT) { transpose_item(args.in[19], 4096, 4096, Wout, args.in[17], args.in[18], 2048, RmId(), scr, r, lane); continue; } r -= I_OUT;
            if (r < I_UP) { transpose_item(args.in[21], 4096, 11008, Wug, args.in[20], args.in[20], 4096, RmUp(), scr, r, lane); continue; } r -= I_UP;
            if (r < I_UP) { transpose_item(args.in[22], 4096, 11008, Wug, args.in[20], args.in[20], 4096, RmGate(), scr, r, lane); continue; } r -= I_UP;
            transpose_item(args.in[25], 11008, 4096, Wdn, nullptr, nullptr, 0, RmId(), scr, r, lane);
        }
        for (int i = gt; i < 320 * 512; i += NGT) { const int rr = i >> 9, c8 = (i & 511) * 8; const int row = rr < 128 ? 2944 + rr : 3648 + (rr - 128);
            *(GAS v4u*)(Wi + (size_t)row * 4096 + c8) = (v4u){0u, 0u, 0u, 0u}; }
        for (int m = gw; m < T; m += NGW) { const float* xr = m < 16384 ? x_p + (size_t)m * DM : x_s + (size_t)(m - 16384) * DM;
            f32x4 v[16]; float s = 0.f;
#pragma unroll
            for (int j = 0; j < 16; ++j) { v[j] = *((const GAS f32x4*)xr + lane + 64 * j); s += (v[j].x * v[j].x + v[j].y * v[j].y) + (v[j].z * v[j].z + v[j].w * v[j].w); }
            s = wave_sum(s); if (lane == 0) rstd_x[m] = 1.0f / sqrtf(s * (1.0f / DM) + EPS);
            GAS v2u* o8 = (GAS v2u*)(bufA + (size_t)m * DM) + lane;
#pragma unroll
            for (int j = 0; j < 16; ++j) o8[64 * j] = (v2u){pg8::cvt_pk_bf16(v[j].x, v[j].y), pg8::cvt_pk_bf16(v[j].z, v[j].w)}; }
        for (int i = gt; i < 8192 * 32; i += NGT) { const int pos = i >> 5, k = i & 31; const double inv = exp(-(double)k * (9.210340371976184 / 32.0));
            double s, c; sincos_d((double)pos * inv, s, c); *(GAS f32x2*)(ropetab + (size_t)i * 2) = (f32x2){(float)c, (float)s}; }
    }
    SEAM(0);

#pragma unroll 1
    for (int rep = 0; rep < PROBE_P1; ++rep)
    if (IN(1)) {
        PHB;
        pg8::Gemm g{bufA, Wi, DM, DM, DM}; pg8::StaticOrder S; S.init(T, 3840, G, bx);
        pg8::EpiWin E{rstd_x, X, qlat, kvlat, krope, stQ, stKV, ropetab};
        pg8::gemm_phase(ldsb, g, S, E);
    }
    SEAM(1);

    if (IN(2)) {
        PHB;
        pg8::Gemm g{X + 256, W1t, 512, 256, 256}; pg8::GroupOrder S{768, 6, G, bx};
        pg8::EpiSsm1 E{X};
        pg8::gemm_phase(ldsb, g, S, E);
        for (int r = gt; r < T; r += NGT) { float s = 0.f;
#pragma unroll
            for (int j = 0; j < 4; ++j) { const f32x4 v = *(const GAS f32x4*)(stQ + (size_t)r * 16 + 4 * j); s += (v.x + v.y) + (v.z + v.w); }
            rstd_q[r] = 1.0f / sqrtf(s * (1.0f / QLAT) + EPS); float s2 = 0.f;
#pragma unroll
            for (int j = 0; j < 2; ++j) { const f32x4 v = *(const GAS f32x4*)(stKV + (size_t)r * 8 + 4 * j); s2 += (v.x + v.y) + (v.z + v.w); }
            rstd_kv[r] = 1.0f / sqrtf(s2 * (1.0f / KVLAT) + EPS); }
    }
    SEAM(2);

    if (IN(3)) {
        PHB;
        if (wave < 4) { const int task = vcu * 4 + wave;
            if (task < 1024) { const int seq = task >> 8, g = (task >> 1) & 127, dir = task & 1, p = lane;
                const int c0 = seq < 2 ? seq * 512 : 1024 + (seq - 2) * 256, nc = seq < 2 ? 512 : 256;
                const double dt = exp((double)args.in[10][dir * 128 + g]); const double are = args.in[4][(dir * 128 + g) * 64 + p], aim = args.in[5][(dir * 128 + g) * 64 + p];
                const double mag = exp(16.0 * dt * are); double sn, cs; sincos_d(16.0 * dt * aim, sn, cs);
                const float ar = (float)(mag * cs), ai = (float)(mag * sn);
                bf16* Xg = X + (size_t)g * NCHUNK * 512 + dir * 128 + p;
                float zr = 0.f, zi = 0.f;
                for (int cb = 0; cb < nc; cb += 16) {
                    unsigned short sre[16], sim[16];
#pragma unroll
                    for (int i = 0; i < 16; ++i) { const int c = dir ? (c0 + nc - 1 - (cb + i)) : (c0 + cb + i); sre[i] = Xg[(size_t)c * 512]; sim[i] = Xg[(size_t)c * 512 + 64]; }
#pragma unroll
                    for (int i = 0; i < 16; ++i) { const int c = dir ? (c0 + nc - 1 - (cb + i)) : (c0 + cb + i);
                        Xg[(size_t)c * 512] = (bf16)f2bf(zr); Xg[(size_t)c * 512 + 64] = (bf16)f2bf(zi);
                        const float sr = bf2f(sre[i]), si = bf2f(sim[i]); const float nr = ar * zr - ai * zi + sr, ni = ar * zi + ai * zr + si; zr = nr; zi = ni; }
                }
            }
        }
        __syncthreads();
        { pg8::Gemm g{qlat, Wq, QLAT, QLAT, QLAT}; pg8::StaticOrder S; S.init(T, QW, G, bx); pg8::EpiQ E{rstd_q, bufA, ropetab}; pg8::gemm_phase(ldsb, g, S, E); }
        { pg8::Gemm g{kvlat, Wkv, KVLAT, KVLAT, KVLAT}; pg8::StaticOrder S; S.init(T, KVW, G, bx); pg8::EpiKV E{rstd_kv, kvb}; pg8::gemm_phase(ldsb, g, S, E); }
    }
    SEAM(3);

    if (IN(4)) {
        PHB;
        pg8::Gemm g{X, W2t, 512, 512, 512}; pg8::GroupOrder S{768, 6, G, bx};
        pg8::EpiSsm2 E{gact};
        pg8::gemm_phase(ldsb, g, S, E);
    }
    SEAM(4);

    if (IN(5)) {
        PHB;
#ifndef NO_GLU
        { pg8::Gemm g{gact, Wglu, MIXW, MIXW, MIXW}; pg8::StaticOrder S; S.init(T, MIXW, G, bx); pg8::EpiGlu E{gact, bufB, stA}; pg8::gemm_phase(ldsb, g, S, E); }
#endif
#ifndef NO_ATTN
        const int xcd = vcu >> 5, cc = vcu & 31; const int nun = (G == 256) ? 6 : (1536 - bx + G - 1) / G;
#pragma unroll 1
        for (int i2 = 0; i2 < PROBE_ATTN * nun; ++i2) { const int i = i2 % nun;
            int bh, qb, seq, rowbase;
            if (G == 256) { if (i < 4) { bh = xcd * 4 + i; qb = cc; seq = 8192; } else { bh = xcd * 4 + 2 * (i - 4) + (cc >> 4); qb = cc & 15; seq = 4096; } }
            else { const int uidx = bx + i * G; if (uidx < 1024) { bh = uidx >> 5; qb = uidx & 31; seq = 8192; } else { const int v = uidx - 1024; bh = v >> 4; qb = v & 15; seq = 4096; } }
            const int b = bh >> 4, h = bh & 15; rowbase = (seq == 8192) ? b * 8192 : 16384 + b * 4096;
            __syncthreads();
            attn::attn_unit(bufA + (size_t)(rowbase + qb * 256) * QW + h * 192, kvb + (size_t)rowbase * KVW + h * 256, kvb + (size_t)rowbase * KVW + h * 256 + 128,
                            krope + (size_t)rowbase * 64, bufB + (size_t)(rowbase + qb * 256) * DM + 2048 + h * 128, stB + (size_t)(rowbase + qb * 256) * 16 + h, seq, (char*)lds);
        }
#endif
    }
    SEAM(5);

    if (IN(6)) {
        PHB;
        for (int r = gt; r < T; r += NGT) { float s = 0.f;
#pragma unroll
            for (int j = 0; j < 8; ++j) { const f32x4 v = *(const GAS f32x4*)(stA + (size_t)r * 32 + 4 * j); s += (v.x + v.y) + (v.z + v.w); }
            const float r1 = 1.0f / sqrtf(s * (1.0f / MIXW) + EPS); float s2 = 0.f;
#pragma unroll
            for (int j = 0; j < 4; ++j) { const f32x4 v = *(const GAS f32x4*)(stB + (size_t)r * 16 + 4 * j); s2 += (v.x + v.y) + (v.z + v.w); }
            const float r2 = 1.0f / sqrtf(s2 * (1.0f / MIXW) + EPS); r2v[r] = r2; ratio[r] = r1 / r2; }
    }
    SEAM(6);

#pragma unroll 1
    for (int rep = 0; rep < PROBE_P7; ++rep)
    if (IN(7)) {
        PHB;
        pg8::Gemm g{bufB, Wout, DM, DM, DM}; pg8::StaticOrder S; S.init(T, DM, G, bx);
        pg8::EpiWout E{x_p, x_s, r2v, ratio, bufA, stA};
        pg8::gemm_phase(ldsb, g, S, E);
    }
    SEAM(7);

    if (IN(8)) {
        PHB;
        for (int r = gt; r < T; r += NGT) { float s = 0.f;
#pragma unroll
            for (int j = 0; j < 16; ++j) { const f32x4 v = *(const GAS f32x4*)(stA + (size_t)r * 64 + 4 * j); s += (v.x + v.y) + (v.z + v.w); }
            rstd_x1[r] = 1.0f / sqrtf(s * (1.0f / DM) + EPS); }
    }
    SEAM(8);

#ifdef PROBE_KLOOP
    if (IN(9)) {
        PHB;
#pragma unroll 1
        for (int ch = 0; ch < 3; ++ch) { pg8::Gemm g{bufA + (size_t)(ch * 8192) * DM, Wug, DM, DM, DM}; pg8::StaticOrder S; S.init(8192, 2 * DFF, G, bx); pg8::EpiNull E0; pg8::gemm_phase(ldsb, g, S, E0); }
    }
#endif
#pragma unroll 1
    for (int ch2 = 0; ch2 < 3 * PROBE_FA; ++ch2) {
        const int ch = ch2 / PROBE_FA; const bool lastrep = (ch2 % PROBE_FA) == PROBE_FA - 1;
        const int rb = ch * 8192;
        if (IN(9 + 3 * ch)) {
        PHB;
            pg8::Gemm g{bufA + (size_t)rb * DM, Wug, DM, DM, DM}; pg8::StaticOrder S; S.init(8192, 2 * DFF, G, bx);
            pg8::EpiFfnA E{rstd_x1, rb, bufB, hup, hgate, args.in[23], args.in[24]};
            pg8::gemm_phase(ldsb, g, S, E);
        }
        SEAM(9 + 3 * ch);
        if (lastrep && IN(10 + 3 * ch)) {
        PHB;
            const float* cw = args.in[23]; const float* cb = args.in[24];
            for (int i = gt; i < 128 * 2 * (DFF / 8); i += NGT) { const int f0 = (i % (DFF / 8)) * 8, sw = i / (DFF / 8), strip = sw >> 1, which = sw & 1;
                const int lrow = strip * 64 + (which ? 63 : 0), grow = rb + lrow, pos = pos_of(grow), len = len_of(grow);
                v4u up0, up1, up2;
                if (which == 0) { up1 = *(const GAS v4u*)(hup + ((size_t)strip * 4 + 0) * DFF + f0); up2 = *(const GAS v4u*)(hup + ((size_t)strip * 4 + 1) * DFF + f0);
                    up0 = (pos == 0) ? (v4u){0u, 0u, 0u, 0u} : *(const GAS v4u*)(hup + ((size_t)(strip - 1) * 4 + 3) * DFF + f0); }
                else { up0 = *(const GAS v4u*)(hup + ((size_t)strip * 4 + 2) * DFF + f0); up1 = *(const GAS v4u*)(hup + ((size_t)strip * 4 + 3) * DFF + f0);
                    up2 = (pos == len - 1) ? (v4u){0u, 0u, 0u, 0u} : *(const GAS v4u*)(hup + ((size_t)(strip + 1) * 4 + 0) * DFF + f0); }
                const v4u gt4 = *(const GAS v4u*)(hgate + ((size_t)strip * 2 + which) * DFF + f0);
                unsigned ow[4];
#pragma unroll
                for (int k = 0; k < 4; ++k) { const int f = f0 + 2 * k;
                    const float a0 = bflo(up0[k]), a1 = bflo(up1[k]), a2 = bflo(up2[k]), b0 = bfhi(up0[k]), b1 = bfhi(up1[k]), b2 = bfhi(up2[k]);
                    const float c0 = cw[f] * a0 + cw[DFF + f] * a1 + cw[2 * DFF + f] * a2 + cb[f], c1 = cw[f + 1] * b0 + cw[DFF + f + 1] * b1 + cw[2 * DFF + f + 1] * b2 + cb[f + 1];
                    ow[k] = pk2(c0 * sigmoidf_fast(c0) * bflo(gt4[k]), c1 * sigmoidf_fast(c1) * bfhi(gt4[k])); }
                *(GAS v4u*)(bufB + (size_t)lrow * DFF + f0) = (v4u){ow[0], ow[1], ow[2], ow[3]}; }
        }
        if (lastrep) SEAM(10 + 3 * ch);
        if (lastrep && IN(11 + 3 * ch)) {
        PHB;
            pg8::Gemm g{bufB, Wdn, DFF, DFF, DFF}; pg8::StaticOrder S; S.init(8192, DM, G, bx);
            pg8::EpiDown E{bufA, rb, stA};
            pg8::gemm_phase(ldsb, g, S, E);
        }
        if (lastrep) SEAM(11 + 3 * ch);
    }

    if (IN(18)) {
        PHB;
        const float* gf = args.in[26];
        for (int m = gw; m < T; m += NGW) { const float s = wave_sum(stA[(size_t)m * 64 + lane]); const float rs = 1.0f / sqrtf(s * (1.0f / DM) + EPS);
            const GAS v4u* xr = (const GAS v4u*)(bufA + (size_t)m * DM) + lane; GAS f32x4* orow = (GAS f32x4*)(xoutf + (size_t)m * DM) + 2 * lane; const GAS f32x4* gr = (const GAS f32x4*)gf + 2 * lane;
#pragma unroll
            for (int j = 0; j < 8; ++j) { const v4u w = xr[64 * j]; const f32x4 g0 = gr[128 * j], g1 = gr[128 * j + 1];
                orow[128 * j] = (f32x4){bflo(w.x) * rs * g0[0], bfhi(w.x) * rs * g0[1], bflo(w.y) * rs * g0[2], bfhi(w.y) * rs * g0[3]};
                orow[128 * j + 1] = (f32x4){bflo(w.z) * rs * g1[0], bfhi(w.z) * rs * g1[1], bflo(w.w) * rs * g1[2], bfhi(w.w) * rs * g1[3]}; } }
    }
#undef IN
#undef SEAM
}

constexpr int N_PHASES = 19;
extern "C" void kernel_launch(void* const* d_in, const int* in_sizes, int n_in, void* d_out, int out_size, void* d_ws, size_t ws_size, hipStream_t stream) {
    static int grid = 0;
    if (grid == 0) {
        if (n_in != 27 || out_size != T * DM || ws_size < WS_END) { fprintf(stderr, "kernel_launch: unexpected shapes (n_in %d out %d ws %zu)\n", n_in, out_size, ws_size); grid = -1; return; }
        int dev = 0, cus = 0, per_cu = 0;
        if (hipGetDevice(&dev) != hipSuccess || hipDeviceGetAttribute(&cus, hipDeviceAttributeMultiprocessorCount, dev) != hipSuccess) { grid = -1; return; }
        if (hipFuncSetAttribute((const void*)enc_fwd, hipFuncAttributeMaxDynamicSharedMemorySize, LDS_BYTES) != hipSuccess) { fprintf(stderr, "kernel_launch: hipFuncSetAttribute failed\n"); grid = -1; return; }
        if (hipOccupancyMaxActiveBlocksPerMultiprocessor(&per_cu, (const void*)enc_fwd, NWAVES * 64, LDS_BYTES) != hipSuccess || per_cu < 1) { fprintf(stderr, "kernel_launch: occupancy query says %d\n", per_cu); }
        (void)hipGetLastError();
        grid = cus;
    }
    if (grid < 0) return;
    if (hipMemsetAsync((char*)d_ws + WS_CTL, 0, CTL_ZERO_BYTES, stream) != hipSuccess) return;
    Args a{};
    for (int i = 0; i < 27; ++i) a.in[i] = (const float*)d_in[i];
    a.out = (float*)d_out; a.ws = (unsigned char*)d_ws;
#ifndef MK_N_LAUNCHES
#define MK_N_LAUNCHES 1
#endif
    if (MK_N_LAUNCHES == 1) { a.ph_lo = 0; a.ph_hi = N_PHASES; hipLaunchKernelGGL(enc_fwd, dim3(grid), dim3(NWAVES * 64), LDS_BYTES, stream, a); }
    else { for (int p = 0; p < N_PHASES; ++p) { a.ph_lo = p; a.ph_hi = p + 1; hipLaunchKernelGGL(enc_fwd, dim3(grid), dim3(NWAVES * 64), LDS_BYTES, stream, a); } }
    const hipError_t le = hipPeekAtLastError();
    if (le != hipSuccess) fprintf(stderr, "kernel_launch: launch failed: %s\n", hipGetErrorName(le));
}
```

Measured before the change: 9.924 ms.

## Stream attention K/R/V tiles with direct global-to-LDS loads and software-pipelined step

Result: no change. 9.739 ms (-1.9%).

```diff
diff --git a/kernel.hip b/kernel.hip
--- a/kernel.hip
+++ b/kernel.hip
@@ -40,8 +40,8 @@
 __device__ __forceinline__ u32x4 pack8(const f32x4 a, const f32x4 b) { u32x4 w; w.x = cvt_pk_bf16(a[0], a[1]); w.y = cvt_pk_bf16(a[2], a[3]); w.z = cvt_pk_bf16(b[0], b[1]); w.w = cvt_pk_bf16(b[2], b[3]); return w; }
 
 template <class Epi, class Sched>
-__device__ __forceinline__ void gemm_phase(PG8_LAS unsigned char* lds, const Gemm g, const Sched& S, const Epi& E) {
-    int tid_l = threadIdx.x; asm volatile("" : "+v"(tid_l));
+__device__ __forceinline__ void gemm_phase(PG8_LAS unsigned char* lds, const Gemm g, const Sched& S, const Epi& E, int tid_in) {
+    int tid_l = tid_in; asm volatile("" : "+v"(tid_l));
     const int tid = tid_l, wid = __builtin_amdgcn_readfirstlane(tid >> 6), lane = tid & 63, wr = wid >> 2, wc = wid & 3, fr = lane & 15, fq = lane >> 4;
     const int K = g.K, nt = K / BK;
     unsigned voffA[2], voffB[2];
@@ -415,9 +415,11 @@
 constexpr int LDQ = 3072, LDK = 4096, LDR = 64, LDO = 4096;
 constexpr int SHM_V = KVBLK * 128 * 2, SHM_K = KVBLK * 128 * 2, SHM_R = KVBLK * 64 * 2;
 constexpr int OFF_V = 0, OFF_K = 2 * SHM_V, OFF_R = OFF_K + 2 * SHM_K, OFF_WS = OFF_R + 2 * SHM_R, OFF_QR = OFF_WS + NW * 64 * 4, SHM_ATTN = OFF_QR + NW * 4096;
-#define KSWZ(row, colB) ((row) * 256 + ((colB) ^ (((row) & 7) << 4)))
+#define KSWZ(row, colB) ((row) * 256 + ((colB) ^ (((row) & 15) << 4)))
 #define RSWZ(row, ch) ((row) * 128 + ((((ch) ^ (((row) >> 1) & 7))) << 4))
 #define SBAR() __builtin_amdgcn_sched_barrier(0)
+__device__ __forceinline__ void glds16(const void* gsrc, unsigned lds_dst) { unsigned keep;
+  asm volatile("s_mov_b32 %0, m0\n\ts_mov_b32 m0, %2\n\ts_nop 0\n\tglobal_load_lds_dwordx4 %1, off\n\ts_mov_b32 m0, %0" : "=&s"(keep) : "v"(gsrc), "s"(lds_dst) : "memory"); }
 __device__ __forceinline__ int crow(int r, int hi) { return (r & 3) + 8 * (r >> 2) + 4 * hi; }
 __device__ __forceinline__ unsigned cvtpk(float lo, float hi) { unsigned r; asm volatile("v_cvt_pk_bf16_f32 %0, %1, %2" : "=v"(r) : "v"(lo), "v"(hi)); return r; }
 
@@ -458,7 +460,7 @@
   PK4(p0, 0, pa0); PK4(p0, 8, pa1); PK4(p1, 0, pa2); PK4(p1, 8, pa3);
 #undef PK4
 }
-__device__ __forceinline__ void qkt(f32x16& p0, f32x16& p1, const char* Ks, const char* Rs, const bf16x8* qr, const char* qrl, int r32, int hi) {
+__device__ __forceinline__ void qkt(f32x16& p0, f32x16& p1, const char* Ks, const char* Rs, const bf16x8* qr, const LAS char* qrl, int r32, int hi) {
   p0 = f32x16{}; p1 = f32x16{};
 #pragma unroll
   for (int g4 = 0; g4 < 2; ++g4) {
@@ -474,7 +476,7 @@
   for (int d0 = 0; d0 < 4; ++d0) { const int ch = d0 * 2 + hi;
     bf16x8 b0 = *reinterpret_cast<const bf16x8*>(Rs + RSWZ(r32, ch));
     bf16x8 b1 = *reinterpret_cast<const bf16x8*>(Rs + RSWZ(32 + r32, ch));
-    const bf16x8 qf = *reinterpret_cast<const bf16x8*>(qrl + d0 * 1024);
+    const bf16x8 qf = *(const LAS bf16x8*)(qrl + d0 * 1024);
     p0 = __builtin_amdgcn_mfma_f32_32x32x16_bf16(b0, qf, p0, 0, 0, 0);
     p1 = __builtin_amdgcn_mfma_f32_32x32x16_bf16(b1, qf, p1, 0, 0, 0); }
 }
@@ -499,72 +501,146 @@
   pv_one<0>(o[0], vb, pa0, pa1, pa2, pa3); pv_one<1>(o[1], vb, pa0, pa1, pa2, pa3); pv_one<2>(o[2], vb, pa0, pa1, pa2, pa3); pv_one<3>(o[3], vb, pa0, pa1, pa2, pa3);
 }
 
+typedef short v4i16_t __attribute__((ext_vector_type(4)));
+__device__ __forceinline__ s16x4 vtr(const LAS char* p) { return __builtin_bit_cast(s16x4, __builtin_amdgcn_ds_read_tr16_b64_v4i16((LAS v4i16_t*)p)); }
+#define PK4S(P, BASE, OUT) do { unsigned a0 = cvtpk(P[BASE + 0], P[BASE + 1]), a1 = cvtpk(P[BASE + 2], P[BASE + 3]);   \
+    unsigned b0 = cvtpk(P[BASE + 4], P[BASE + 5]), b1 = cvtpk(P[BASE + 6], P[BASE + 7]);                              \
+    auto r0 = __builtin_amdgcn_permlane32_swap(a0, b0, false, false); auto r1 = __builtin_amdgcn_permlane32_swap(a1, b1, false, false); \
+    u32x4 w = {r0[0], r1[0], r0[1], r1[1]}; OUT = *reinterpret_cast<bf16x8*>(&w); } while (0)
+__device__ __forceinline__ void attn_step(f32x16& c0, f32x16& c1, f32x16& q0, f32x16& q1, const LAS char* Kc, const LAS char* Rc, const LAS char* Vp,
+                                          const bf16x8* qr, const LAS char* qrl, f32x16* o, float alp, float& l_reg, float& m_reg, float& mnc, float& alc, int ky, int rz, int hi) {
+  constexpr float C = SCALE * 1.4426950408889634f;
+  bf16x8 kf[2][2]; bf16x8 pa0, pa1, pa2, pa3; s16x4 vl[2][2], vh[2][2]; float ps = 0.f, pmax;
+#define KLD(SET, D0) do { const int ca_ = ((D0) * 32) ^ ky; kf[SET][0] = *(const LAS bf16x8*)(Kc + ca_); kf[SET][1] = *(const LAS bf16x8*)(Kc + 8192 + ca_); } while (0)
+#define RLD(SET, D) do { const int ca_ = ((((D) * 2 + hi) ^ rz) << 4); kf[SET][0] = *(const LAS bf16x8*)(Rc + ca_); kf[SET][1] = *(const LAS bf16x8*)(Rc + 4096 + ca_); } while (0)
+#define VLD(SET, D0, KP) do { vl[SET][0] = vtr(Vp + (D0) * 512 + (2 * (KP)) * 4096); vh[SET][0] = vtr(Vp + (D0) * 512 + (2 * (KP)) * 4096 + 2048); \
+    vl[SET][1] = vtr(Vp + (D0) * 512 + (2 * (KP) + 1) * 4096); vh[SET][1] = vtr(Vp + (D0) * 512 + (2 * (KP) + 1) * 4096 + 2048); } while (0)
+#define QKM(SET, QF) do { c0 = __builtin_amdgcn_mfma_f32_32x32x16_bf16(kf[SET][0], QF, c0, 0, 0, 0); c1 = __builtin_amdgcn_mfma_f32_32x32x16_bf16(kf[SET][1], QF, c1, 0, 0, 0); } while (0)
+#define VPK(SET, K) (bf16x8){vl[SET][K][0], vl[SET][K][1], vl[SET][K][2], vl[SET][K][3], vh[SET][K][0], vh[SET][K][1], vh[SET][K][2], vh[SET][K][3]}
+#define PVM(SET, D0, PA, PB) do { o[D0] = __builtin_amdgcn_mfma_f32_32x32x16_bf16(PA, VPK(SET, 0), o[D0], 0, 0, 0); o[D0] = __builtin_amdgcn_mfma_f32_32x32x16_bf16(PB, VPK(SET, 1), o[D0], 0, 0, 0); } while (0)
+#define PIN(x) asm volatile("" : "+v"(x))
+#define EXPQ1(B) do { _Pragma("unroll") for (int r_ = (B); r_ < (B) + 4; ++r_) q1[r_] = __builtin_amdgcn_exp2f(q1[r_]); } while (0)
+#define SUM8(P, B) do { _Pragma("unroll") for (int r_ = (B); r_ < (B) + 8; ++r_) ps += P[r_]; } while (0)
+#define EXPC0(B) do { _Pragma("unroll") for (int r_ = (B); r_ < (B) + 4; ++r_) c0[r_] = __builtin_amdgcn_exp2f(c0[r_]); } while (0)
+  KLD(0, 0); SBAR();
+  KLD(1, 1); c0 = __builtin_amdgcn_mfma_f32_32x32x16_bf16(kf[0][0], qr[0], f32x16{}, 0, 0, 0); c1 = __builtin_amdgcn_mfma_f32_32x32x16_bf16(kf[0][1], qr[0], f32x16{}, 0, 0, 0); EXPQ1(0); PIN(q1); SBAR();
+  KLD(0, 2); QKM(1, qr[1]); EXPQ1(4); PIN(q1); SBAR();
+  KLD(1, 3); QKM(0, qr[2]); EXPQ1(8); PIN(q1); SBAR();
+  KLD(0, 4); QKM(1, qr[3]); EXPQ1(12); PIN(q1); SBAR();
+  KLD(1, 5); QKM(0, qr[4]); SUM8(q0, 0); PIN(ps); SBAR();
+  KLD(0, 6); QKM(1, qr[5]); SUM8(q0, 8); PIN(ps); SBAR();
+  KLD(1, 7); QKM(0, qr[6]); SUM8(q1, 0); PIN(ps); SBAR();
+  RLD(0, 0); QKM(1, qr[7]); SUM8(q1, 8); PIN(ps); SBAR();
+  { RLD(1, 1); const bf16x8 qf = *(const LAS bf16x8*)(qrl); QKM(0, qf);
+    { auto rr = __builtin_amdgcn_permlane32_swap(__float_as_uint(ps), __float_as_uint(ps), false, false); ps = __uint_as_float(rr[0]) + __uint_as_float(rr[1]); }
+    l_reg = l_reg * alp + ps; PK4S(q0, 0, pa0); PIN(pa0); PIN(l_reg); } SBAR();
+  { RLD(0, 2); const bf16x8 qf = *(const LAS bf16x8*)(qrl + 1024); QKM(1, qf); PK4S(q0, 8, pa1); PIN(pa1); } SBAR();
+  { RLD(1, 3); const bf16x8 qf = *(const LAS bf16x8*)(qrl + 2048); QKM(0, qf); PK4S(q1, 0, pa2); PIN(pa2); } SBAR();
+  { VLD(0, 0, 0); const bf16x8 qf = *(const LAS bf16x8*)(qrl + 3072); QKM(1, qf); PK4S(q1, 8, pa3); PIN(pa3); } SBAR();
+  VLD(1, 0, 1); PVM(0, 0, pa0, pa1);
+  pmax = c0[0];
+#pragma unroll
+  for (int r = 1; r < 16; ++r) pmax = fmaxf(pmax, c0[r]);
+  PIN(pmax); SBAR();
+  VLD(0, 1, 0); PVM(1, 0, pa2, pa3);
+#pragma unroll
+  for (int r = 0; r < 16; ++r) pmax = fmaxf(pmax, c1[r]);
+  PIN(pmax); SBAR();
+  VLD(1, 1, 1); PVM(0, 1, pa0, pa1);
+  { auto rr = __builtin_amdgcn_permlane32_swap(__float_as_uint(pmax), __float_as_uint(pmax), false, false); pmax = fmaxf(__uint_as_float(rr[0]), __uint_as_float(rr[1])); }
+  if (__builtin_expect(__all(pmax - m_reg <= THR / SCALE), 1)) { mnc = m_reg; alc = 1.f; }
+  else { mnc = fmaxf(m_reg, pmax); alc = __builtin_amdgcn_exp2f((m_reg - mnc) * C); m_reg = mnc; }
+  const float mnC = -mnc * C;
+#pragma unroll
+  for (int r = 0; r < 16; ++r) c0[r] = fmaf(c0[r], C, mnC);
+  PIN(c0); SBAR();
+  VLD(0, 2, 0); PVM(1, 1, pa2, pa3);
+#pragma unroll
+  for (int r = 0; r < 16; ++r) c1[r] = fmaf(c1[r], C, mnC);
+  PIN(c1); SBAR();
+  VLD(1, 2, 1); PVM(0, 2, pa0, pa1); EXPC0(0); PIN(c0); SBAR();
+  VLD(0, 3, 0); PVM(1, 2, pa2, pa3); EXPC0(4); PIN(c0); SBAR();
+  VLD(1, 3, 1); PVM(0, 3, pa0, pa1); EXPC0(8); PIN(c0); SBAR();
+  PVM(1, 3, pa2, pa3); EXPC0(12); PIN(c0); SBAR();
+#undef KLD
+#undef RLD
+#undef VLD
+#undef QKM
+#undef VPK
+#undef PVM
+#undef EXPQ1
+#undef PIN
+#undef SUM8
+#undef EXPC0
+}
+
 __device__ __forceinline__ void attn_unit(const bf16* __restrict__ Qb, const bf16* __restrict__ Kh, const bf16* __restrict__ Vh, const bf16* __restrict__ Rh,
-                                          bf16* __restrict__ Ob, float* __restrict__ st, int seq, char* lds) {
-  int tid_l = threadIdx.x; asm volatile("" : "+v"(tid_l));
-  const int tid = tid_l, wid = tid >> 6, lane = tid & 63, r32 = lane & 31, hi = lane >> 5;
+                                          bf16* __restrict__ Ob, float* __restrict__ st, int seq, char* lds, int tid_in) {
+  const int wid = tid_in;
+  int lane_l = (int)__builtin_amdgcn_mbcnt_hi(~0u, __builtin_amdgcn_mbcnt_lo(~0u, 0u)); asm volatile("" : "+v"(lane_l));
+  const int lane = lane_l, tid = wid * 64 + lane, r32 = lane & 31, hi = lane >> 5; (void)tid;
   char* V_lds = lds + OFF_V; char* K_lds = lds + OFF_K; char* R_lds = lds + OFF_R;
   float* ws = (float*)(lds + OFF_WS) + wid * 64; float* li_l = ws; float* al_l = ws + 32;
   float m_reg = -1e30f, l_reg = 0; f32x16 o[4] = {}; bf16x8 qr[8];
   const bf16* Qw = Qb + (long)(wid * QBLK + r32) * LDQ + hi * 8;
 #pragma unroll
-  for (int d0 = 0; d0 < 8; ++d0) qr[d0] = *reinterpret_cast<const bf16x8*>(Qw + d0 * 16);
-  char* qrl = lds + OFF_QR + wid * 4096 + lane * 16;
-#pragma unroll
-  for (int d0 = 0; d0 < 4; ++d0) *reinterpret_cast<bf16x8*>(qrl + d0 * 1024) = *reinterpret_cast<const bf16x8*>(Qw + (8 + d0) * 16);
-  const int sr = tid >> 4, sc = (tid & 15) * 8, vst0 = v_st(sr, sc), vst1 = v_st(32 + sr, sc);
-  const int rr_ = tid >> 3, rch = tid & 7, rst = RSWZ(rr_, rch);
+  for (int d0 = 0; d0 < 8; ++d0) qr[d0] = *(const GAS bf16x8*)(Qw + d0 * 16);
+  LAS char* qrl = (LAS char*)(lds + OFF_QR + wid * 4096 + lane * 16);
+#pragma unroll
+  for (int d0 = 0; d0 < 4; ++d0) *(LAS bf16x8*)(qrl + d0 * 1024) = *(const GAS bf16x8*)(Qw + (8 + d0) * 16);
+  unsigned kof0, kof1, rof, vof0, vof1;
+  { const int q0 = wid, q1 = wid + 8;
+    { const int row = 4 * q0 + (lane >> 4), ch = (lane & 15) ^ (row & 15); kof0 = (unsigned)(row * LDK + ch * 8) * 2u; }
+    { const int row = 4 * q1 + (lane >> 4), ch = (lane & 15) ^ (row & 15); kof1 = (unsigned)(row * LDK + ch * 8) * 2u; }
+    { const int row = 8 * q0 + (lane >> 3), ch = (lane & 7) ^ ((row >> 1) & 7); rof = (unsigned)(row * LDR + ch * 8) * 2u; }
+    { const int st = 2 * q0 + (lane >> 5), gi = lane & 31, kk = (st >> 2) * 8 + (gi >> 2), c = (st & 3) * 32 + (gi & 3) * 8, k = (kk & ~0xC) | ((kk & 4) << 1) | ((kk & 8) >> 1); vof0 = (unsigned)(k * LDK + c) * 2u; }
+    { const int st = 2 * q1 + (lane >> 5), gi = lane & 31, kk = (st >> 2) * 8 + (gi >> 2), c = (st & 3) * 32 + (gi & 3) * 8, k = (kk & ~0xC) | ((kk & 4) << 1) | ((kk & 8) >> 1); vof1 = (unsigned)(k * LDK + c) * 2u; } }
+  const unsigned lds0 = (unsigned)(uintptr_t)lds;
+  const unsigned dK = (unsigned)__builtin_amdgcn_readfirstlane(lds0 + OFF_K + wid * 1024), dR = (unsigned)__builtin_amdgcn_readfirstlane(lds0 + OFF_R + wid * 1024), dV = (unsigned)__builtin_amdgcn_readfirstlane(lds0 + OFF_V + wid * 1024);
+#define DMA_KR(t, st) do { const char* kb_ = (const char*)Kh + (size_t)(t) * (KVBLK * LDK * 2); const char* rb_ = (const char*)Rh + (size_t)(t) * (KVBLK * LDR * 2); \
+    glds16(kb_ + kof0, dK + (st) * SHM_K); glds16(kb_ + kof1, dK + (st) * SHM_K + 8192); glds16(rb_ + rof, dR + (st) * SHM_R); } while (0)
+#define DMA_V(t, st) do { const char* vb_ = (const char*)Vh + (size_t)(t) * (KVBLK * LDK * 2); glds16(vb_ + vof0, dV + (st) * SHM_V); glds16(vb_ + vof1, dV + (st) * SHM_V + 8192); } while (0)
+#define WAIT_BAR() asm volatile("s_waitcnt vmcnt(0) lgkmcnt(0)\n\ts_barrier" ::: "memory")
   const int vb0 = (int)(uintptr_t)V_lds + v_rd_base(lane);
-  struct { bf16x8 vs0, vs1, ks0, ks1, rs0; } sr_[1];
-#define SLOAD(i, k0) do { sr_[i].vs0 = *reinterpret_cast<const bf16x8*>(&Vh[(long)((k0) + sr) * LDK + sc]); sr_[i].vs1 = *reinterpret_cast<const bf16x8*>(&Vh[(long)((k0) + 32 + sr) * LDK + sc]); \
-    sr_[i].ks0 = *reinterpret_cast<const bf16x8*>(&Kh[(long)((k0) + sr) * LDK + sc]); sr_[i].ks1 = *reinterpret_cast<const bf16x8*>(&Kh[(long)((k0) + 32 + sr) * LDK + sc]); \
-    sr_[i].rs0 = *reinterpret_cast<const bf16x8*>(&Rh[(long)((k0) + rr_) * LDR + rch * 8]); } while (0)
-#define SWRITE(b, i) do { *(bf16x8*)(V_lds + (b) * SHM_V + vst0) = sr_[i].vs0;          \
-    *(bf16x8*)(V_lds + (b) * SHM_V + vst1) = sr_[i].vs1; int kc = sc * 2;               \
-    *(bf16x8*)(K_lds + (b) * SHM_K + KSWZ(sr, kc)) = sr_[i].ks0;                       \
-    *(bf16x8*)(K_lds + (b) * SHM_K + KSWZ(32 + sr, kc)) = sr_[i].ks1;                  \
-    *(bf16x8*)(R_lds + (b) * SHM_R + rst) = sr_[i].rs0; } while (0)
-#define SWAIT() asm volatile("s_waitcnt vmcnt(0)" ::: "memory")
 #define RESC(a) do { if (__any((a) < 1.f)) { if (hi == 0) al_l[r32] = (a); asm volatile("s_waitcnt lgkmcnt(0)" ::: "memory"); \
     _Pragma("unroll") for (int d = 0; d < 4; ++d) _Pragma("unroll") for (int r = 0; r < 16; ++r) o[d][r] *= al_l[crow(r, hi)]; } } while (0)
   f32x16 pA0, pA1, pB0, pB1; float mnA, mnB, alA, alB; bf16x8 pa0, pa1, pa2, pa3; const int NT = seq / KVBLK;
-  SLOAD(0, 0); asm volatile("s_waitcnt vmcnt(0)" ::: "memory"); SWRITE(0, 0); __syncthreads();
+  DMA_KR(0, 0); DMA_V(0, 0); WAIT_BAR();
+  DMA_KR(1, 1);
   qkt(pA0, pA1, K_lds, R_lds, qr, qrl, r32, hi); partialSM(pA0, pA1, m_reg, mnA, alA);
-  SLOAD(0, KVBLK);
-  SWAIT(); SWRITE(1, 0); __syncthreads();
+  WAIT_BAR();
+  const LAS char* Kc0 = (const LAS char*)K_lds + r32 * 256; const LAS char* Rc0 = (const LAS char*)R_lds + r32 * 128; const LAS char* Vp0 = (const LAS char*)V_lds + v_rd_base(lane);
+  const int ky = (hi * 16) ^ ((r32 & 15) << 4), rz = (r32 >> 1) & 7;
 #pragma unroll 1
   for (int j = 1; j + 1 < NT; j += 2) {
-    SBAR(); qkt(pB0, pB1, K_lds + SHM_K, R_lds + SHM_R, qr, qrl, r32, hi);
-    finishSM(pA0, pA1, alA, l_reg, pa0, pa1, pa2, pa3); SBAR();
-    SLOAD(0, (j + 1) * KVBLK); SBAR();
-    pv_d0(o, vb0, pa0, pa1, pa2, pa3); partialSM(pB0, pB1, m_reg, mnB, alB);
-    __syncthreads(); SWAIT(); SWRITE(0, 0);
-    RESC(alB); __syncthreads();
-    SBAR(); qkt(pA0, pA1, K_lds, R_lds, qr, qrl, r32, hi);
-    finishSM(pB0, pB1, alB, l_reg, pa0, pa1, pa2, pa3); SBAR();
-    SLOAD(0, (j + 2) * KVBLK); SBAR();
-    pv_d0(o, vb0 + SHM_V, pa0, pa1, pa2, pa3); partialSM(pA0, pA1, m_reg, mnA, alA);
-    __syncthreads(); SWAIT(); SWRITE(1, 0);
-    RESC(alA); __syncthreads();
+    DMA_KR(j + 1, 0); DMA_V(j, 1);
+    attn_step(pB0, pB1, pA0, pA1, Kc0 + SHM_K, Rc0 + SHM_R, Vp0, qr, qrl, o, alA, l_reg, m_reg, mnB, alB, ky, rz, hi);
+    RESC(alB); WAIT_BAR();
+    if (j + 2 < NT) DMA_KR(j + 2, 1);
+    DMA_V(j + 1, 0);
+    attn_step(pA0, pA1, pB0, pB1, Kc0, Rc0, Vp0 + SHM_V, qr, qrl, o, alB, l_reg, m_reg, mnA, alA, ky, rz, hi);
+    RESC(alA); WAIT_BAR();
   }
+  DMA_V(NT - 1, 1);
   SBAR(); qkt(pB0, pB1, K_lds + SHM_K, R_lds + SHM_R, qr, qrl, r32, hi);
   finishSM(pA0, pA1, alA, l_reg, pa0, pa1, pa2, pa3); SBAR();
   pv_d0(o, vb0, pa0, pa1, pa2, pa3); partialSM(pB0, pB1, m_reg, mnB, alB);
-  __syncthreads(); RESC(alB);
+  RESC(alB); WAIT_BAR();
   finishSM(pB0, pB1, alB, l_reg, pa0, pa1, pa2, pa3); SBAR();
   pv_d0(o, vb0 + SHM_V, pa0, pa1, pa2, pa3);
   if (hi == 0) li_l[r32] = l_reg; asm volatile("s_waitcnt lgkmcnt(0)" ::: "memory");
-  GAS bf16* Ow = (GAS bf16*)Ob + (long)(wid * QBLK + 4 * hi) * LDO + r32; GAS float* stw = (GAS float*)st + (long)(wid * QBLK + 4 * hi) * 16;
+  int lane_e = (int)__builtin_amdgcn_mbcnt_hi(~0u, __builtin_amdgcn_mbcnt_lo(~0u, 0u)); asm volatile("" : "+v"(lane_e)); const int r32e = lane_e & 31, hie = lane_e >> 5;
+  GAS bf16* Ow = (GAS bf16*)Ob + (long)(wid * QBLK + 4 * hie) * LDO + r32e; GAS float* stw = (GAS float*)st + (long)(wid * QBLK + 4 * hie) * 16;
   asm volatile("" : "+v"(Ow), "+v"(stw));
 #pragma unroll
-  for (int r = 0; r < 16; ++r) { const int ro = (r & 3) + 8 * (r >> 2); const float rl = __builtin_amdgcn_rcpf(li_l[ro + 4 * hi]); float ss = 0.f;
+  for (int r = 0; r < 16; ++r) { const int ro = (r & 3) + 8 * (r >> 2); const float rl = __builtin_amdgcn_rcpf(li_l[ro + 4 * hie]); float ss = 0.f;
 #pragma unroll
     for (int d0 = 0; d0 < 4; ++d0) { const float v = o[d0][r] * rl; ss += v * v; Ow[(long)ro * LDO + d0 * 32] = (bf16)f2bf(v); }
     ss += __shfl_xor(ss, 1); ss += __shfl_xor(ss, 2); ss += __shfl_xor(ss, 4); ss += __shfl_xor(ss, 8); ss += __shfl_xor(ss, 16);
-    if (r32 == 0) stw[ro * 16] = ss; }
-#undef SLOAD
-#undef SWRITE
-#undef SWAIT
+    if (r32e == 0) stw[ro * 16] = ss; }
+#undef DMA_KR
+#undef DMA_V
+#undef WAIT_BAR
 #undef RESC
 }
 #undef KSWZ
@@ -673,7 +749,10 @@
 }
 template <class RowMap>
 __device__ __forceinline__ void transpose_item(const float* W, int K, int N, bf16* WT, const float* g1, const float* g2, int ksplit, RowMap rm, LAS float* scr, int item, int lane) {
-    const int nblk = N / 64, kb = item / nblk, nb = item % nblk, k0 = 64 * kb, n0 = 64 * nb;
+    const int nblk = N / 64; int kb, nb;
+    if ((nblk & 3) == 0) { const int w = item & 7, rest = item >> 3, q = nblk >> 2; nb = (rest % q) * 4 + (w & 3); kb = (rest / q) * 2 + (w >> 2); }
+    else { kb = item / nblk; nb = item % nblk; }
+    const int k0 = 64 * kb, n0 = 64 * nb;
     f32x2 wv[32];
     const GAS f32x2* wp = (const GAS f32x2*)((const GAS float*)W + (size_t)(k0 + (lane >> 5)) * N + n0) + (lane & 31);
 #pragma unroll
@@ -786,11 +865,12 @@
     extern __shared__ __attribute__((aligned(16))) unsigned char lds[];
     LAS unsigned char* ldsb = (LAS unsigned char*)lds;
     volatile LAS unsigned* MISC = (volatile LAS unsigned*)(ldsb + MISC_OFF);
+    const int wave0 = __builtin_amdgcn_readfirstlane(threadIdx.x >> 6);
     const int G = gridDim.x, bx = blockIdx.x; const int vcu = (G % 8 == 0) ? (bx % 8) * (G / 8) + bx / 8 : bx;
     const int NGW = G * NWAVES, NGT = G * NWAVES * 64;
     gu32* ctl = (gu32*)(args.ws + WS_CTL);
 #define PHB unsigned char* wsl = args.ws; unsigned char* outl = (unsigned char*)args.out; asm volatile("" : "+s"(wsl), "+s"(outl)); \
-    int tid = threadIdx.x; asm volatile("" : "+v"(tid)); const int lane = tid & 63, wave = __builtin_amdgcn_readfirstlane(tid >> 6); \
+    int tid = wave0 * 64 + (int)__builtin_amdgcn_mbcnt_hi(~0u, __builtin_amdgcn_mbcnt_lo(~0u, 0u)); asm volatile("" : "+v"(tid)); const int lane = tid & 63, wave = wave0; \
     const int gw = vcu * NWAVES + wave, gt = vcu * (NWAVES * 64) + tid; (void)lane; (void)gw; (void)gt; (void)wsl; (void)outl
 #define x_p (args.in[0])
 #define x_s (args.in[1])
@@ -844,7 +924,13 @@
         LAS float* scr = (LAS float*)(ldsb + wave * 16384);
         constexpr int I_IN = 64 * 55, I_GLU = 32 * 32, I_Q = 14 * 48, I_KV = 8 * 64, I_OUT = 64 * 64, I_UP = 64 * 172, I_DN = 172 * 64;
         constexpr int NITEMS = I_IN + I_GLU + I_Q + I_KV + I_OUT + 2 * I_UP + I_DN;
-        for (int it = gw; it < NITEMS; it += NGW) {
+#ifndef PROBE_TR
+#define PROBE_TR 1
+#endif
+#ifndef PROBE_X
+#define PROBE_X 1
+#endif
+        for (int it2 = gw; it2 < PROBE_TR * NITEMS; it2 += NGW) { const int it = it2 % NITEMS;
             int r = it;
             if (r < I_IN) { transpose_item(args.in[2], 4096, 3520, Wi, args.in[3], args.in[3], 4096, RmWin(), scr, r, lane); continue; } r -= I_IN;
             if (r < I_GLU) { transpose_item(args.in[12], 2048, 2048, Wglu, nullptr, nullptr, 0, RmId(), scr, r, lane); continue; } r -= I_GLU;
@@ -857,7 +943,7 @@
         }
         for (int i = gt; i < 320 * 512; i += NGT) { const int rr = i >> 9, c8 = (i & 511) * 8; const int row = rr < 128 ? 2944 + rr : 3648 + (rr - 128);
             *(GAS v4u*)(Wi + (size_t)row * 4096 + c8) = (v4u){0u, 0u, 0u, 0u}; }
-        for (int m = gw; m < T; m += NGW) { const float* xr = m < 16384 ? x_p + (size_t)m * DM : x_s + (size_t)(m - 16384) * DM;
+        for (int m2 = gw; m2 < PROBE_X * T; m2 += NGW) { const int m = m2 % T; const float* xr = m < 16384 ? x_p + (size_t)m * DM : x_s + (size_t)(m - 16384) * DM;
             f32x4 v[16]; float s = 0.f;
 #pragma unroll
             for (int j = 0; j < 16; ++j) { v[j] = *((const GAS f32x4*)xr + lane + 64 * j); s += (v[j].x * v[j].x + v[j].y * v[j].y) + (v[j].z * v[j].z + v[j].w * v[j].w); }
@@ -876,7 +962,7 @@
         PHB;
         pg8::Gemm g{bufA, Wi, DM, DM, DM}; pg8::StaticOrder S; S.init(T, 3840, G, bx);
         pg8::EpiWin E{rstd_x, X, qlat, kvlat, krope, stQ, stKV, ropetab};
-        pg8::gemm_phase(ldsb, g, S, E);
+        pg8::gemm_phase(ldsb, g, S, E, tid);
     }
     SEAM(1);
 
@@ -884,7 +970,7 @@
         PHB;
         pg8::Gemm g{X + 256, W1t, 512, 256, 256}; pg8::GroupOrder S{768, 6, G, bx};
         pg8::EpiSsm1 E{X};
-        pg8::gemm_phase(ldsb, g, S, E);
+        pg8::gemm_phase(ldsb, g, S, E, tid);
         for (int r = gt; r < T; r += NGT) { float s = 0.f;
 #pragma unroll
             for (int j = 0; j < 4; ++j) { const f32x4 v = *(const GAS f32x4*)(stQ + (size_t)r * 16 + 4 * j); s += (v.x + v.y) + (v.z + v.w); }
@@ -903,7 +989,7 @@
                 const double dt = exp((double)args.in[10][dir * 128 + g]); const double are = args.in[4][(dir * 128 + g) * 64 + p], aim = args.in[5][(dir * 128 + g) * 64 + p];
                 const double mag = exp(16.0 * dt * are); double sn, cs; sincos_d(16.0 * dt * aim, sn, cs);
                 const float ar = (float)(mag * cs), ai = (float)(mag * sn);
-                bf16* Xg = X + (size_t)g * NCHUNK * 512 + dir * 128 + p;
+                GAS bf16* Xg = (GAS bf16*)X + (size_t)g * NCHUNK * 512 + dir * 128 + p;
                 float zr = 0.f, zi = 0.f;
                 for (int cb = 0; cb < nc; cb += 16) {
                     unsigned short sre[16], sim[16];
@@ -917,8 +1003,8 @@
             }
         }
         __syncthreads();
-        { pg8::Gemm g{qlat, Wq, QLAT, QLAT, QLAT}; pg8::StaticOrder S; S.init(T, QW, G, bx); pg8::EpiQ E{rstd_q, bufA, ropetab}; pg8::gemm_phase(ldsb, g, S, E); }
-        { pg8::Gemm g{kvlat, Wkv, KVLAT, KVLAT, KVLAT}; pg8::StaticOrder S; S.init(T, KVW, G, bx); pg8::EpiKV E{rstd_kv, kvb}; pg8::gemm_phase(ldsb, g, S, E); }
+        { pg8::Gemm g{qlat, Wq, QLAT, QLAT, QLAT}; pg8::StaticOrder S; S.init(T, QW, G, bx); pg8::EpiQ E{rstd_q, bufA, ropetab}; pg8::gemm_phase(ldsb, g, S, E, tid); }
+        { pg8::Gemm g{kvlat, Wkv, KVLAT, KVLAT, KVLAT}; pg8::StaticOrder S; S.init(T, KVW, G, bx); pg8::EpiKV E{rstd_kv, kvb}; pg8::gemm_phase(ldsb, g, S, E, tid); }
     }
     SEAM(3);
 
@@ -926,14 +1012,14 @@
         PHB;
         pg8::Gemm g{X, W2t, 512, 512, 512}; pg8::GroupOrder S{768, 6, G, bx};
         pg8::EpiSsm2 E{gact};
-        pg8::gemm_phase(ldsb, g, S, E);
+        pg8::gemm_phase(ldsb, g, S, E, tid);
     }
     SEAM(4);
 
     if (IN(5)) {
         PHB;
 #ifndef NO_GLU
-        { pg8::Gemm g{gact, Wglu, MIXW, MIXW, MIXW}; pg8::StaticOrder S; S.init(T, MIXW, G, bx); pg8::EpiGlu E{gact, bufB, stA}; pg8::gemm_phase(ldsb, g, S, E); }
+        { pg8::Gemm g{gact, Wglu, MIXW, MIXW, MIXW}; pg8::StaticOrder S; S.init(T, MIXW, G, bx); pg8::EpiGlu E{gact, bufB, stA}; pg8::gemm_phase(ldsb, g, S, E, tid); }
 #endif
 #ifndef NO_ATTN
         const int xcd = vcu >> 5, cc = vcu & 31; const int nun = (G == 256) ? 6 : (1536 - bx + G - 1) / G;
@@ -945,7 +1031,7 @@
             const int b = bh >> 4, h = bh & 15; rowbase = (seq == 8192) ? b * 8192 : 16384 + b * 4096;
             __syncthreads();
             attn::attn_unit(bufA + (size_t)(rowbase + qb * 256) * QW + h * 192, kvb + (size_t)rowbase * KVW + h * 256, kvb + (size_t)rowbase * KVW + h * 256 + 128,
-                            krope + (size_t)rowbase * 64, bufB + (size_t)(rowbase + qb * 256) * DM + 2048 + h * 128, stB + (size_t)(rowbase + qb * 256) * 16 + h, seq, (char*)lds);
+                            krope + (size_t)rowbase * 64, bufB + (size_t)(rowbase + qb * 256) * DM + 2048 + h * 128, stB + (size_t)(rowbase + qb * 256) * 16 + h, seq, (char*)lds, wave0);
         }
 #endif
     }
@@ -969,7 +1055,7 @@
         PHB;
         pg8::Gemm g{bufB, Wout, DM, DM, DM}; pg8::StaticOrder S; S.init(T, DM, G, bx);
         pg8::EpiWout E{x_p, x_s, r2v, ratio, bufA, stA};
-        pg8::gemm_phase(ldsb, g, S, E);
+        pg8::gemm_phase(ldsb, g, S, E, tid);
     }
     SEAM(7);
 
@@ -986,7 +1072,7 @@
     if (IN(9)) {
         PHB;
 #pragma unroll 1
-        for (int ch = 0; ch < 3; ++ch) { pg8::Gemm g{bufA + (size_t)(ch * 8192) * DM, Wug, DM, DM, DM}; pg8::StaticOrder S; S.init(8192, 2 * DFF, G, bx); pg8::EpiNull E0; pg8::gemm_phase(ldsb, g, S, E0); }
+        for (int ch = 0; ch < 3; ++ch) { pg8::Gemm g{bufA + (size_t)(ch * 8192) * DM, Wug, DM, DM, DM}; pg8::StaticOrder S; S.init(8192, 2 * DFF, G, bx); pg8::EpiNull E0; pg8::gemm_phase(ldsb, g, S, E0, tid); }
     }
 #endif
 #pragma unroll 1
@@ -997,7 +1083,7 @@
         PHB;
             pg8::Gemm g{bufA + (size_t)rb * DM, Wug, DM, DM, DM}; pg8::StaticOrder S; S.init(8192, 2 * DFF, G, bx);
             pg8::EpiFfnA E{rstd_x1, rb, bufB, hup, hgate, args.in[23], args.in[24]};
-            pg8::gemm_phase(ldsb, g, S, E);
+            pg8::gemm_phase(ldsb, g, S, E, tid);
         }
         SEAM(9 + 3 * ch);
         if (lastrep && IN(10 + 3 * ch)) {
@@ -1024,7 +1110,7 @@
         PHB;
             pg8::Gemm g{bufB, Wdn, DFF, DFF, DFF}; pg8::StaticOrder S; S.init(8192, DM, G, bx);
             pg8::EpiDown E{bufA, rb, stA};
-            pg8::gemm_phase(ldsb, g, S, E);
+            pg8::gemm_phase(ldsb, g, S, E, tid);
         }
         if (lastrep) SEAM(11 + 3 * ch);
     }
```
